# Kernel optimization log

Hardware: AMD Instinct MI355X
Metric: run time of the kernel (lower is better)

## Reference

```python
"""Hybrid bidirectional encoder trunk: 4 interleaved layers.

Layer i uses token mixer (i mod 2): 0 -> grouped Fourier mixing (FNet style),
1 -> windowed grouped-query attention with per-head sink logits, QK-norm and a
shared T5 relative-position bias. Every layer is followed by an expert-choice
SwiGLU mixture-of-experts channel mixer. Every sub-layer is pre-RMSNorm and is
modulated by adaLN shift / scale / gate computed from the conditioning vector c.

Inputs:  x (BATCH, SEQ, D_MODEL) float32, c (BATCH, D_MODEL) float32, weights.
Output:  (BATCH, SEQ, D_MODEL).
"""
import math
import jax, jax.numpy as jnp
from jax import lax

D_MODEL = 1024
BATCH = 2
SEQ = 8192
DEPTH = 4

N_MIXERS = 2
FOURIER_GROUPS = 4
GROUP_DIM = D_MODEL // FOURIER_GROUPS
HEAD_DIM = 64
N_HEADS = D_MODEL // HEAD_DIM
N_KV_HEADS = N_HEADS // 4
GQA_GROUP = N_HEADS // N_KV_HEADS
WINDOW = 128
BLOCK = 128
N_BUCKETS = 32
MAX_DISTANCE = 128
N_EXPERTS = 16
CAPACITY_FACTOR = 2
D_EXPERT = 2 * D_MODEL
EPS = 1e-6
NEG_INF = -1e30
N_FOURIER_LAYERS = (DEPTH + 1) // 2
N_ATTN_LAYERS = DEPTH // 2


def rms_norm(x, gain):
    xf = x.astype(jnp.float32)
    y = xf * lax.rsqrt(jnp.mean(xf * xf, axis=-1, keepdims=True) + EPS)
    return (y * gain.astype(jnp.float32)).astype(x.dtype)


def modulate(x, gain, shift, scale):
    return rms_norm(x, gain) * (1 + scale[:, None, :]) + shift[:, None, :]


def t5_buckets(rel):
    half = N_BUCKETS // 2
    max_exact = half // 2
    ret = jnp.where(rel > 0, half, 0)
    n = jnp.abs(rel)
    nf = jnp.maximum(n, 1).astype(jnp.float32)
    large = max_exact + (jnp.log(nf / max_exact) / math.log(MAX_DISTANCE / max_exact)
                         * (half - max_exact)).astype(jnp.int32)
    large = jnp.minimum(large, half - 1)
    return ret + jnp.where(n < max_exact, n, large)


def fourier_mix(h, w_out):
    B, S, D = h.shape
    hg = h.astype(jnp.float32).reshape(B, S, FOURIER_GROUPS, GROUP_DIM)
    mixed = jnp.fft.fft2(hg, axes=(1, 3), norm="ortho").real
    return mixed.reshape(B, S, D).astype(h.dtype) @ w_out


def windowed_gqa(h, w_qkv, w_out, q_gain, k_gain, sink, rel_bias):
    B, S, D = h.shape
    nb = S // BLOCK
    qkv = h @ w_qkv
    q, k, v = jnp.split(qkv, [N_HEADS * HEAD_DIM, (N_HEADS + N_KV_HEADS) * HEAD_DIM], axis=-1)
    q = rms_norm(q.reshape(B, S, N_HEADS, HEAD_DIM), q_gain)
    k = rms_norm(k.reshape(B, S, N_KV_HEADS, HEAD_DIM), k_gain)
    v = v.reshape(B, S, N_KV_HEADS, HEAD_DIM)
    qb = q.reshape(B, nb, BLOCK, N_KV_HEADS, GQA_GROUP, HEAD_DIM)

    def band(t):
        tp = jnp.pad(t, ((0, 0), (BLOCK, BLOCK), (0, 0), (0, 0)))
        tp = tp.reshape(B, nb + 2, BLOCK, N_KV_HEADS, HEAD_DIM)
        return jnp.concatenate([tp[:, :-2], tp[:, 1:-1], tp[:, 2:]], axis=2)

    kb, vb = band(k), band(v)
    scores = jnp.einsum('bnqhgd,bnjhd->bnhgqj', qb, kb).astype(jnp.float32) * (HEAD_DIM ** -0.5)

    q_off = jnp.arange(BLOCK)
    k_off = jnp.arange(3 * BLOCK) - BLOCK
    rel = k_off[None, :] - q_off[:, None]
    bias = rel_bias.astype(jnp.float32)[t5_buckets(rel)]
    bias = jnp.transpose(bias, (2, 0, 1)).reshape(N_KV_HEADS, GQA_GROUP, BLOCK, 3 * BLOCK)
    key_pos = jnp.arange(nb)[:, None] * BLOCK + k_off[None, :]
    valid = (jnp.abs(rel) <= WINDOW)[None] & ((key_pos >= 0) & (key_pos < S))[:, None, :]
    scores = jnp.where(valid[None, :, None, None], scores + bias, NEG_INF)

    sink_l = sink.astype(jnp.float32).reshape(N_KV_HEADS, GQA_GROUP)[None, None, :, :, None, None]
    m = jnp.maximum(scores.max(axis=-1, keepdims=True), sink_l)
    p = jnp.exp(scores - m)
    probs = (p / (p.sum(axis=-1, keepdims=True) + jnp.exp(sink_l - m))).astype(h.dtype)
    out = jnp.einsum('bnhgqj,bnjhd->bnqhgd', probs, vb).reshape(B, S, D)
    return out @ w_out


def ec_moe(h, w_router, w_gate, w_up, w_down):
    B, S, D = h.shape
    cap = CAPACITY_FACTOR * S // N_EXPERTS
    logits = jnp.einsum('bsd,de->bse', h, w_router).astype(jnp.float32)
    affinity = jax.nn.softmax(logits, axis=-1)
    gate, idx = lax.top_k(jnp.swapaxes(affinity, 1, 2), cap)
    xin = jax.vmap(lambda hb, ib: hb[ib])(h, idx)
    g = jnp.einsum('becd,edf->becf', xin, w_gate)
    u = jnp.einsum('becd,edf->becf', xin, w_up)
    y = jnp.einsum('becf,efd->becd', jax.nn.silu(g) * u, w_down)
    y = y * gate[..., None].astype(y.dtype)
    flat_idx = (idx + jnp.arange(B)[:, None, None] * S).reshape(-1)
    out = jnp.zeros((B * S, D), dtype=y.dtype).at[flat_idx].add(y.reshape(-1, D))
    return out.reshape(B, S, D)


def setup_inputs(seed: int = 0) -> dict:
    key = jax.random.key(seed)
    ks = jax.random.split(key, 20)
    D, F, E = D_MODEL, D_EXPERT, N_EXPERTS
    QKV = (N_HEADS + 2 * N_KV_HEADS) * HEAD_DIM
    nrm = jax.random.normal
    f32 = jnp.float32
    return {
        "x": nrm(ks[0], (BATCH, SEQ, D), f32),
        "c": nrm(ks[1], (BATCH, D), f32),
        "w_ada": nrm(ks[2], (DEPTH, D, 6 * D), f32) * (0.5 * D ** -0.5),
        "b_ada": nrm(ks[3], (DEPTH, 6 * D), f32) * 0.01,
        "norm_mix": 1.0 + 0.02 * nrm(ks[4], (DEPTH, D), f32),
        "norm_ffn": 1.0 + 0.02 * nrm(ks[5], (DEPTH, D), f32),
        "w_fourier_out": nrm(ks[6], (N_FOURIER_LAYERS, D, D), f32) * D ** -0.5,
        "w_qkv": nrm(ks[7], (N_ATTN_LAYERS, D, QKV), f32) * D ** -0.5,
        "w_attn_out": nrm(ks[8], (N_ATTN_LAYERS, N_HEADS * HEAD_DIM, D), f32) * (N_HEADS * HEAD_DIM) ** -0.5,
        "q_gain": 1.0 + 0.02 * nrm(ks[9], (N_ATTN_LAYERS, HEAD_DIM), f32),
        "k_gain": 1.0 + 0.02 * nrm(ks[10], (N_ATTN_LAYERS, HEAD_DIM), f32),
        "sink": nrm(ks[11], (N_ATTN_LAYERS, N_HEADS), f32),
        "rel_bias": 0.5 * nrm(ks[12], (N_BUCKETS, N_HEADS), f32),
        "w_router": nrm(ks[13], (DEPTH, D, E), f32) * D ** -0.5,
        "w_gate": nrm(ks[14], (DEPTH, E, D, F), f32) * D ** -0.5,
        "w_up": nrm(ks[15], (DEPTH, E, D, F), f32) * D ** -0.5,
        "w_down": nrm(ks[16], (DEPTH, E, F, D), f32) * F ** -0.5,
    }


def reference(x, c, w_ada, b_ada, norm_mix, norm_ffn, w_fourier_out, w_qkv, w_attn_out,
              q_gain, k_gain, sink, rel_bias, w_router, w_gate, w_up, w_down):
    c_act = jax.nn.silu(c)
    for layer in range(DEPTH):
        mod = c_act @ w_ada[layer] + b_ada[layer]
        sh1, sc1, g1, sh2, sc2, g2 = jnp.split(mod, 6, axis=-1)
        h = modulate(x, norm_mix[layer], sh1, sc1)
        j = layer // N_MIXERS
        if layer % N_MIXERS == 0:
            y = fourier_mix(h, w_fourier_out[j])
        else:
            y = windowed_gqa(h, w_qkv[j], w_attn_out[j], q_gain[j], k_gain[j], sink[j], rel_bias)
        x = x + g1[:, None, :] * y
        h = modulate(x, norm_ffn[layer], sh2, sc2)
        x = x + g2[:, None, :] * ec_moe(h, w_router[layer], w_gate[layer], w_up[layer], w_down[layer])
    return x
```

## Files before the change

### kernel.hip

```cpp
#include <hip/hip_runtime.h>
#include <math.h>
#include <stdint.h>
#include <stdio.h>

namespace pg8 {
#define PG8_LAS __attribute__((address_space(3)))
typedef unsigned short bf16_t;
typedef short bf16x8 __attribute__((ext_vector_type(8)));
typedef float f32x4 __attribute__((ext_vector_type(4)));
typedef unsigned u32x4 __attribute__((ext_vector_type(4)));
constexpr int BM = 256, BK = 64, HALF = 128, HTB = HALF * BK * 2  , STAGE_BYTES = 8 * HTB, NXCD = 8;

__host__ __device__ __forceinline__ int lds_byte(int r, int c) { const int st = (r >> 4) * 2 + (c >> 5), rr = r & 15, cc = c & 31, ob = rr * 64 + cc * 2; return st * 1024 + (ob ^ (((ob >> 9) & 1) << 5)); }
__host__ __device__ __forceinline__ void stage_rc(int b, int& R, int& C) { const int st = b / 1024, sb = b % 1024, swz = sb ^ (((sb >> 9) & 1) << 5); R = (st >> 1) * 16 + swz / 64; C = (st & 1) * 32 + (swz % 64) / 2; }
__host__ __device__ __forceinline__ int perm32(int rho) { const int n = rho >> 4, i = rho & 15; return 8 * (i >> 2) + 4 * n + (i & 3); }

struct Unit { const char* A; const char* B; int pm, pn; };

__device__ __forceinline__ bool tile_of(int i, int G, int c, int nM, int nN, int wgm, int& tm, int& tn) {
    const int nwg = nM * nN; const long L = (long)i * G + c; if (L >= nwg) return false;
    int wgid = (int)L; { const int q = nwg / NXCD, r = nwg % NXCD, xcd = wgid % NXCD, off = wgid / NXCD; wgid = (xcd < r ? xcd * (q + 1) : r * (q + 1) + (xcd - r) * q) + off; }
    const int nig = wgm * nN, gid = wgid / nig, fm = gid * wgm, gsz = (nM - fm) < wgm ? (nM - fm) : wgm;
    tm = fm + ((wgid % nig) % gsz); tn = (wgid % nig) / gsz; return true;
}

__device__ __forceinline__ unsigned cvt_pk_bf16(float lo, float hi) { unsigned r; asm volatile("v_cvt_pk_bf16_f32 %0, %1, %2" : "=v"(r) : "v"(lo), "v"(hi)); return r; }

template <class Epi, class Sched, int K, int lda, int ldb, bool ALIGN_EPI = true, bool SP2 = true>
__device__ __forceinline__ void gemm_phase(PG8_LAS unsigned char* lds, const Sched& S, const Epi& E) {
    int tid_l = threadIdx.x; asm volatile("" : "+v"(tid_l));
    const int tid = tid_l, wid = __builtin_amdgcn_readfirstlane(tid >> 6), lane = tid & 63, wr = wid >> 2, wc = wid & 3, fr = lane & 15, fq = lane >> 4;
    const int nt = K / BK;
    unsigned voffA[2], voffB[2];
#pragma unroll
    for (int i = 0; i < 2; ++i) { int R, C; stage_rc(tid * 16 + i * 8192, R, C); const int Rb = Epi::PERM ? ((R & ~31) + perm32(R & 31)) : R;
        voffA[i] = (unsigned)(R * lda + C) * 2u; voffB[i] = (unsigned)(Rb * ldb + C) * 2u; }
    const size_t kstep = (size_t)(BK * 2);
    const size_t hstepA = (size_t)HALF * lda * 2, hstepB = (size_t)HALF * ldb * 2;
    const unsigned ldsw = (unsigned)wid * 1024u;
    const int aoff = lds_byte(wr * 64 + fr, fq * 8), boff = lds_byte(wc * 32 + fr, fq * 8);
#define PG8_SA(b, h) (((b) * 2 + (h)) * HTB)
#define PG8_SB(b, h) ((4 + (b) * 2 + (h)) * HTB)
#define PG8_STAGE(bufoff, gbase, voff) do { _Pragma("unroll") for (int _i = 0; _i < 2; ++_i) \
        __builtin_amdgcn_global_load_lds((const unsigned*)((const char*)(gbase) + (voff)[_i]), (PG8_LAS unsigned*)(lds + (bufoff) + ldsw + _i * 8192), 16, 0, 0); } while (0)
#define PG8_LDA(dst, b, h) do { _Pragma("unroll") for (int m = 0; m < 4; ++m) _Pragma("unroll") for (int k = 0; k < 2; ++k) dst[m][k] = *(const PG8_LAS bf16x8*)(lds + PG8_SA(b, h) + aoff + m * 2048 + k * 1024); } while (0)
#define PG8_LDB(dst, b, h) do { _Pragma("unroll") for (int n = 0; n < 2; ++n) _Pragma("unroll") for (int k = 0; k < 2; ++k) dst[n][k] = *(const PG8_LAS bf16x8*)(lds + PG8_SB(b, h) + boff + n * 2048 + k * 1024); } while (0)
#define PG8_MMA(ai, bj, At, Bt) do { __builtin_amdgcn_s_setprio(1); _Pragma("unroll") for (int m = 0; m < 4; ++m) _Pragma("unroll") for (int n = 0; n < 2; ++n) _Pragma("unroll") for (int k = 0; k < 2; ++k) \
        acc[ai][bj][m][n] = __builtin_amdgcn_mfma_f32_16x16x32_bf16(Bt[n][k], At[m][k], acc[ai][bj][m][n], 0, 0, 0); __builtin_amdgcn_s_setprio(0); } while (0)
#define PG8_WAIT_V(n) asm volatile("s_waitcnt vmcnt(" #n ")" ::: "memory")
#define PG8_WAIT_L(n) asm volatile("s_waitcnt lgkmcnt(" #n ")" ::: "memory")
#define PG8_BAR __builtin_amdgcn_s_barrier()
#define PG8_SCHED __builtin_amdgcn_sched_barrier(0)
    Unit cur, nxt; int ui = 0;
    if (!S.next(0, cur)) return;
    f32x4 acc[2][2][4][2];
#pragma unroll
    for (int a = 0; a < 2; ++a)
#pragma unroll
        for (int b = 0; b < 2; ++b)
#pragma unroll
            for (int m = 0; m < 4; ++m)
#pragma unroll
                for (int n = 0; n < 2; ++n) acc[a][b][m][n] = (f32x4){0.f, 0.f, 0.f, 0.f};
    bf16x8 At[4][2], B0[2][2], B1[2][2];
    const char* cA = cur.A; const char* cB = cur.B;
    if constexpr (SP2) {
        PG8_STAGE(PG8_SB(0, 0), cB, voffB); PG8_STAGE(PG8_SB(0, 1), cB + hstepB, voffB); PG8_STAGE(PG8_SA(0, 0), cA, voffA); PG8_STAGE(PG8_SA(0, 1), cA + hstepA, voffA);
        if (wr == 1) PG8_BAR;
        PG8_WAIT_V(2); PG8_BAR;
        PG8_STAGE(PG8_SB(1, 0), cB + kstep, voffB); PG8_STAGE(PG8_SA(1, 0), cA + kstep, voffA); PG8_STAGE(PG8_SB(1, 1), cB + hstepB + kstep, voffB);
        PG8_WAIT_V(6); PG8_BAR;
    } else {
        PG8_STAGE(PG8_SB(0, 0), cB, voffB); PG8_STAGE(PG8_SA(0, 0), cA, voffA); PG8_STAGE(PG8_SB(0, 1), cB + hstepB, voffB); PG8_STAGE(PG8_SA(0, 1), cA + hstepA, voffA);
        if (wr == 1) PG8_BAR;
        PG8_WAIT_V(4); PG8_BAR;
        PG8_STAGE(PG8_SB(1, 0), cB + kstep, voffB); PG8_STAGE(PG8_SA(1, 0), cA + kstep, voffA); PG8_STAGE(PG8_SB(1, 1), cB + hstepB + kstep, voffB);
        PG8_WAIT_V(6); PG8_BAR;
    }
    for (;;) {
        const bool has_next = S.next(ui + 1, nxt);
        const char* nA = has_next ? nxt.A : cA; const char* nB = has_next ? nxt.B : cB;
        for (int t = 0; t < nt; t += 2) {
            const bool last = (t == nt - 2);
            const char* a1 = cA + (size_t)(t + 1) * kstep;
            const char* a2 = last ? nA : cA + (size_t)(t + 2) * kstep; const char* b2 = last ? nB : cB + (size_t)(t + 2) * kstep;
            const char* a3 = a2 + kstep; const char* b3 = b2 + kstep;
            if constexpr (SP2) {
            PG8_LDB(B0, 0, 0); PG8_LDB(B1, 0, 1); PG8_SCHED; PG8_LDA(At, 0, 0); PG8_STAGE(PG8_SA(1, 1), a1 + hstepA, voffA);
            PG8_WAIT_V(8); PG8_WAIT_L(0); PG8_BAR; PG8_MMA(0, 0, At, B0); PG8_MMA(0, 1, At, B1); PG8_BAR; PG8_SCHED;
            PG8_LDA(At, 0, 1); PG8_STAGE(PG8_SB(0, 0), b2, voffB); PG8_STAGE(PG8_SB(0, 1), b2 + hstepB, voffB); PG8_STAGE(PG8_SA(0, 0), a2, voffA);
            PG8_WAIT_V(8); PG8_WAIT_L(0); PG8_BAR; PG8_MMA(1, 0, At, B0); PG8_MMA(1, 1, At, B1); PG8_BAR; PG8_SCHED;
            PG8_LDB(B0, 1, 0); PG8_LDB(B1, 1, 1); PG8_SCHED; PG8_LDA(At, 1, 0); PG8_STAGE(PG8_SA(0, 1), a2 + hstepA, voffA);
            PG8_WAIT_V(8); PG8_WAIT_L(0); PG8_BAR; PG8_MMA(0, 0, At, B0); PG8_MMA(0, 1, At, B1); PG8_BAR; PG8_SCHED;
            PG8_LDA(At, 1, 1); PG8_STAGE(PG8_SB(1, 0), b3, voffB); PG8_STAGE(PG8_SB(1, 1), b3 + hstepB, voffB); PG8_STAGE(PG8_SA(1, 0), a3, voffA);
            PG8_WAIT_V(8); PG8_WAIT_L(0); PG8_BAR; PG8_MMA(1, 0, At, B0); PG8_MMA(1, 1, At, B1); PG8_BAR; PG8_SCHED;
            } else {
            PG8_LDB(B0, 0, 0); PG8_SCHED; PG8_LDA(At, 0, 0); PG8_STAGE(PG8_SA(1, 1), a1 + hstepA, voffA);
            PG8_WAIT_L(8); PG8_BAR; PG8_WAIT_L(0); PG8_MMA(0, 0, At, B0); PG8_BAR; PG8_SCHED;
            PG8_LDB(B1, 0, 1); PG8_STAGE(PG8_SB(0, 0), b2, voffB);
            PG8_BAR; PG8_WAIT_L(0); PG8_MMA(0, 1, At, B1); PG8_BAR;
            PG8_LDA(At, 0, 1); PG8_STAGE(PG8_SA(0, 0), a2, voffA);
            PG8_BAR; PG8_WAIT_L(0); PG8_MMA(1, 0, At, B0); PG8_BAR; PG8_SCHED;
            PG8_STAGE(PG8_SB(0, 1), b2 + hstepB, voffB);
            PG8_WAIT_V(6); PG8_BAR; PG8_MMA(1, 1, At, B1); PG8_BAR;
            PG8_LDB(B0, 1, 0); PG8_SCHED; PG8_LDA(At, 1, 0); PG8_STAGE(PG8_SA(0, 1), a2 + hstepA, voffA);
            PG8_WAIT_L(8); PG8_BAR; PG8_WAIT_L(0); PG8_MMA(0, 0, At, B0); PG8_BAR; PG8_SCHED;
            PG8_LDB(B1, 1, 1); PG8_STAGE(PG8_SB(1, 0), b3, voffB);
            PG8_BAR; PG8_WAIT_L(0); PG8_MMA(0, 1, At, B1); PG8_BAR;
            PG8_LDA(At, 1, 1); PG8_STAGE(PG8_SA(1, 0), a3, voffA);
            PG8_BAR; PG8_WAIT_L(0); PG8_MMA(1, 0, At, B0); PG8_BAR; PG8_SCHED;
            PG8_STAGE(PG8_SB(1, 1), b3 + hstepB, voffB);
            PG8_WAIT_V(6); PG8_BAR; PG8_MMA(1, 1, At, B1); PG8_BAR;
            }
        }
        if constexpr (ALIGN_EPI) { if (wr == 0) PG8_BAR; }
        { int t2 = threadIdx.x; asm volatile("" : "+v"(t2)); const int l2 = t2 & 63; E(acc, cur, wr, wc, l2 & 15, l2 >> 4); }
        if constexpr (false) { E(acc, cur, wr, wc, fr, fq); }
        if (!has_next) break;
#pragma unroll
        for (int a = 0; a < 2; ++a)
#pragma unroll
            for (int b = 0; b < 2; ++b)
#pragma unroll
                for (int m = 0; m < 4; ++m)
#pragma unroll
                    for (int n = 0; n < 2; ++n) acc[a][b][m][n] = (f32x4){0.f, 0.f, 0.f, 0.f};
        cur = nxt; cA = nA; cB = nB; ++ui;
        if constexpr (ALIGN_EPI) { if (wr == 1) PG8_BAR; }
    }
    PG8_WAIT_V(0);
    if constexpr (!ALIGN_EPI) { if (wr == 0) PG8_BAR; }
    PG8_BAR;
    #undef PG8_SA
#undef PG8_SB
#undef PG8_STAGE
#undef PG8_LDA
#undef PG8_LDB
#undef PG8_MMA
#undef PG8_WAIT_V
#undef PG8_WAIT_L
#undef PG8_BAR
#undef PG8_SCHED
}

__device__ __forceinline__ float silu_f(float g) { return g * __builtin_amdgcn_rcpf(1.0f + __builtin_amdgcn_exp2f(-1.44269504f * g)); }
struct EpiSwiGLU { static constexpr bool PERM = true, AFTER_DRAIN = false; bf16_t* O; long long ldc;
    __device__ __forceinline__ void operator()(const f32x4 (&acc)[2][2][4][2], const Unit& u, int wr, int wc, int fr, int fq) const {
        const int row0 = u.pm * BM + wr * 64 + fr, col0 = u.pn * HALF + wc * 32 + 8 * fq;
#pragma unroll
        for (int ai = 0; ai < 2; ++ai)
#pragma unroll
            for (int m = 0; m < 4; ++m) { bf16_t* rowp = O + (size_t)(row0 + ai * HALF + m * 16) * ldc + col0;
                const f32x4 g0 = acc[ai][0][m][0], g1 = acc[ai][0][m][1], u0 = acc[ai][1][m][0], u1 = acc[ai][1][m][1];
                u32x4 w; w.x = cvt_pk_bf16(silu_f(g0[0]) * u0[0], silu_f(g0[1]) * u0[1]); w.y = cvt_pk_bf16(silu_f(g0[2]) * u0[2], silu_f(g0[3]) * u0[3]);
                w.z = cvt_pk_bf16(silu_f(g1[0]) * u1[0], silu_f(g1[1]) * u1[1]); w.w = cvt_pk_bf16(silu_f(g1[2]) * u1[2], silu_f(g1[3]) * u1[3]);
                *(u32x4*)rowp = w; }
    }
};
struct EpiBf16 { static constexpr bool PERM = true, AFTER_DRAIN = false; bf16_t* O; long long ldc; const float* rs; float scale; int coff;
    __device__ __forceinline__ void operator()(const f32x4 (&acc)[2][2][4][2], const Unit& u, int wr, int wc, int fr, int fq) const {
        const int row0 = u.pm * BM + wr * 64 + fr, col0 = coff + u.pn * BM + wc * 32 + 8 * fq;
#pragma unroll
        for (int ai = 0; ai < 2; ++ai)
#pragma unroll
            for (int m = 0; m < 4; ++m) { const int row = row0 + ai * HALF + m * 16; bf16_t* rowp = O + (size_t)row * ldc + col0; const float s = rs ? rs[row] : scale;
#pragma unroll
                for (int bj = 0; bj < 2; ++bj) { const f32x4 v0 = acc[ai][bj][m][0] * s, v1 = acc[ai][bj][m][1] * s;
                    u32x4 w; w.x = cvt_pk_bf16(v0[0], v0[1]); w.y = cvt_pk_bf16(v0[2], v0[3]); w.z = cvt_pk_bf16(v1[0], v1[1]); w.w = cvt_pk_bf16(v1[2], v1[3]);
                    *(u32x4*)(rowp + bj * HALF) = w; } }
    }
};
struct EpiResid { static constexpr bool PERM = false, AFTER_DRAIN = false; float* X; const float* g;
    __device__ __forceinline__ void operator()(const f32x4 (&acc)[2][2][4][2], const Unit& u, int wr, int wc, int fr, int fq) const {
        const int row0 = u.pm * BM + wr * 64 + fr, col0 = u.pn * BM + wc * 32 + 4 * fq;
        const float* gp = g + (size_t)((u.pm * BM) >> 13) * 6144 + col0;
        f32x4 gv[2][2];
#pragma unroll
        for (int bj = 0; bj < 2; ++bj)
#pragma unroll
            for (int n = 0; n < 2; ++n) gv[bj][n] = *(const f32x4*)(gp + bj * HALF + n * 16);
#pragma unroll
        for (int ai = 0; ai < 2; ++ai)
#pragma unroll
            for (int m = 0; m < 4; ++m) { float* rowp = X + (size_t)(row0 + ai * HALF + m * 16) * 1024 + col0;
#pragma unroll
                for (int bj = 0; bj < 2; ++bj)
#pragma unroll
                    for (int n = 0; n < 2; ++n) { f32x4* p = (f32x4*)(rowp + bj * HALF + n * 16); *p = *p + gv[bj][n] * acc[ai][bj][m][n]; } }
    }
};
struct EpiF32 { static constexpr bool PERM = false, AFTER_DRAIN = false; float* C; long long ldc;
    __device__ __forceinline__ void operator()(const f32x4 (&acc)[2][2][4][2], const Unit& u, int wr, int wc, int fr, int fq) const {
        const int row0 = u.pm * BM + wr * 64 + fr, col0 = u.pn * BM + wc * 32 + 4 * fq;
#pragma unroll
        for (int ai = 0; ai < 2; ++ai)
#pragma unroll
            for (int m = 0; m < 4; ++m) { float* rowp = C + (size_t)(row0 + ai * HALF + m * 16) * ldc + col0;
#pragma unroll
                for (int bj = 0; bj < 2; ++bj)
#pragma unroll
                    for (int n = 0; n < 2; ++n) *(f32x4*)(rowp + bj * HALF + n * 16) = acc[ai][bj][m][n]; }
    }
};
struct SchedPlain { const char* A; const char* B; size_t a_tile, b_tile; int nM, nN, G, c, wgm, pad;
    __device__ __forceinline__ bool next(int i, Unit& u) const { int tm, tn; if (!tile_of(i, G, c, nM, nN, wgm, tm, tn)) return false;
        u.pm = tm; u.pn = tn; u.A = A + (size_t)tm * a_tile; u.B = B + (size_t)tn * b_tile; return true; } };
struct SchedMoE { const char* A; const char* B; size_t a_tile, b_tile; int nN, G, c, pad;
    __device__ __forceinline__ bool next(int i, Unit& u) const { int tm, tn; if (!tile_of(i, G, c, 128, nN, 8, tm, tn)) return false;
        const int e = tm >> 3, b = (tm >> 2) & 1, r = tm & 3, pm = ((b * 16 + e) << 2) + r;
        u.pm = pm; u.pn = tn; u.A = A + (size_t)pm * a_tile; u.B = B + (size_t)(e * nN + tn) * b_tile; return true; } };
}

constexpr int D = 1024, NB = 2, S = 8192, DEPTH = 4, T = NB * S;
constexpr int NG = 4, GD = 256, HD = 64, NH = 16, NKV = 4, WIN = 128, NE = 16, CAP = 1024, DE = 2048, QKVN = 1536;
constexpr float EPS = 1e-6f;
constexpr int NWAVES = 8, NTHR = 512;

constexpr size_t MiB = 1u << 20;
constexpr size_t WS_CTL = 0, CTL_ZERO_BYTES = 1 * MiB;
constexpr size_t WS_MOD = 1 * MiB;
constexpr size_t WS_TAB = 2 * MiB;
constexpr size_t WS_MBT = 4 * MiB;
constexpr size_t WS_WQKV = 8 * MiB;
constexpr size_t WS_WAO = 14 * MiB;
constexpr size_t WS_WFO = 18 * MiB;
constexpr size_t WS_WFF = 22 * MiB;
constexpr size_t WS_CS = 30 * MiB;
constexpr size_t WS_AFF = 32 * MiB;
constexpr size_t WS_IDX = 33 * MiB;
constexpr size_t WS_GATE = 33 * MiB + 512 * 1024;
constexpr size_t WS_SLOT = 34 * MiB;
constexpr size_t WS_MISC = 35 * MiB;
constexpr size_t WS_PAR = 36 * MiB;
constexpr int PAR_NMIX = 0, PAR_NFFN = 4096, PAR_QG = 8192, PAR_KG = 8192 + 128, PAR_SINK = 8192 + 256, PAR_WR = 16384;
constexpr size_t WS_H = 64 * MiB;
constexpr size_t WS_XIN = 96 * MiB;
constexpr size_t WS_ACT = 160 * MiB;
constexpr size_t WS_Y = 288 * MiB;
constexpr size_t WS_QKV = 352 * MiB;
constexpr size_t WS_O = 400 * MiB;
constexpr size_t WS_TA = 432 * MiB;
constexpr size_t WS_YF = 464 * MiB;
constexpr size_t WS_PQ = 496 * MiB;
constexpr size_t WS_W1 = 576 * MiB;
constexpr size_t WS_W2 = 1088 * MiB;
constexpr size_t WS_GOLD = 1344 * MiB;
constexpr size_t WS_END = 1792 * MiB;
constexpr int CW_BAR = 4096;

constexpr int RING_BYTES = 133120;
constexpr int MISC_OFF = RING_BYTES;
constexpr int LDS_BYTES = 147456;

#define GAS __attribute__((address_space(1)))
#define LAS __attribute__((address_space(3)))
typedef unsigned short bf16;
typedef unsigned v4u __attribute__((ext_vector_type(4)));
typedef unsigned v2u __attribute__((ext_vector_type(2)));
typedef float f32x4 __attribute__((ext_vector_type(4)));
typedef short bf16x8 __attribute__((ext_vector_type(8)));
#define LDS_WAIT() asm volatile("s_waitcnt lgkmcnt(0)" ::: "memory")
#define VM_WAIT() asm volatile("s_waitcnt vmcnt(0)" ::: "memory")
__device__ __forceinline__ unsigned f2bf(float f) { unsigned u = __builtin_bit_cast(unsigned, f); return (u + 0x7fffu + ((u >> 16) & 1u)) >> 16; }
__device__ __forceinline__ unsigned pk2(float lo, float hi) { return f2bf(lo) | (f2bf(hi) << 16); }
__device__ __forceinline__ float bf_lo(unsigned w) { return __builtin_bit_cast(float, w << 16); }
__device__ __forceinline__ float bf_hi(unsigned w) { return __builtin_bit_cast(float, w & 0xffff0000u); }
__device__ __forceinline__ float shx(float v, int o, int lane) { return __builtin_bit_cast(float, __builtin_amdgcn_ds_bpermute((lane ^ o) << 2, __builtin_bit_cast(int, v))); }
__device__ __forceinline__ unsigned shl_from(unsigned v, int src_lane) { return (unsigned)__builtin_amdgcn_ds_bpermute((src_lane & 63) << 2, (int)v); }
__device__ __forceinline__ float wave_sum(float v, int lane) {
#pragma unroll
    for (int o = 1; o < 64; o <<= 1) v += shx(v, o, lane);
    return v;
}

#define XB_TMO      128
#define XB_XCNT(j)  (256  + 64 * (j))
#define XB_XSUB(j)  (1280 + 64 * (j))
#define XB_XGEN(j)  (2304 + 64 * (j))
#define XB_TOP      3328
#define XB_TOPGEN   3392
#define XCD_BAR_WORDS 3456
#define XB_SPIN_CAP (1u << 18)

__device__ __forceinline__ unsigned xb_ld(unsigned* p)              { return __hip_atomic_load(p, __ATOMIC_RELAXED, __HIP_MEMORY_SCOPE_AGENT); }
__device__ __forceinline__ unsigned xb_add(unsigned* p, unsigned v) { return __hip_atomic_fetch_add(p, v, __ATOMIC_RELAXED, __HIP_MEMORY_SCOPE_AGENT); }
__device__ __forceinline__ unsigned xb_xcc_id() { return (unsigned)__builtin_amdgcn_s_getreg((3 << 11) | 20) & 0xFu; }
#define XB_SPIN(cond, bar) do { unsigned _sp = 0; while (cond) { __builtin_amdgcn_s_sleep(1); \
    if ((++_sp & 255u) == 0u) { if (xb_ld(&(bar)[XB_TMO])) break; if (_sp > XB_SPIN_CAP) { atomicAdd(&(bar)[XB_TMO], 1u); break; } } } } while (0)

struct XcdBarrier {
    unsigned* bar; unsigned x;
    volatile LAS unsigned* st;
};

__device__ __forceinline__ XcdBarrier xcd_barrier_post(unsigned* bar, volatile LAS unsigned* st) {
    XcdBarrier b; b.bar = bar; b.x = xb_xcc_id(); b.st = st;
    if (threadIdx.x == 0) (void)xb_add(&bar[XB_XCNT(b.x)], 1u);
    return b;
}
__device__ __forceinline__ void xcd_barrier_complete(unsigned* bar, unsigned x, unsigned& nloc, unsigned& nx) {
    const unsigned G = gridDim.x * gridDim.y * gridDim.z;
    unsigned sum, cnt, mine, sp = 0u;
    for (;;) {
        sum = 0u; cnt = 0u; mine = 0u;
#pragma unroll
        for (unsigned j = 0; j < 16; ++j) { const unsigned c = xb_ld(&bar[XB_XCNT(j)]); sum += c; cnt += (c > 0u) ? 1u : 0u; mine = (j == x) ? c : mine; }
        if (sum == G) break;
        __builtin_amdgcn_s_sleep(1);
        if ((++sp & 255u) == 0u) { if (xb_ld(&bar[XB_TMO])) break; if (sp > XB_SPIN_CAP) { atomicAdd(&bar[XB_TMO], 1u); break; } }
    }
    nloc = mine > 0u ? mine : 1u; nx = cnt > 0u ? cnt : 1u;
}

__device__ __forceinline__ void xcd_barrier(const XcdBarrier& b) {
    asm volatile("s_waitcnt vmcnt(0)" ::: "memory");
    __syncthreads();
    if (threadIdx.x == 0) {
        unsigned* bar = b.bar;
        __builtin_amdgcn_s_waitcnt(0);
        unsigned nloc = b.st[0], nx = b.st[1];
        if (nloc == 0u) { xcd_barrier_complete(bar, b.x, nloc, nx); b.st[0] = nloc; b.st[1] = nx; }
        const unsigned old = xb_add(&bar[XB_XSUB(b.x)], 1u);
        const unsigned gen = old / nloc;
        if (old + 1u == (gen + 1u) * nloc) {
            __builtin_amdgcn_fence(__ATOMIC_RELEASE, "agent");
            asm volatile("s_waitcnt vmcnt(0)" ::: "memory");
            const unsigned og = xb_add(&bar[XB_TOP], 1u);
            const unsigned tg = og / nx;
            if (og + 1u == (tg + 1u) * nx) xb_add(&bar[XB_TOPGEN], 1u);
            else XB_SPIN(xb_ld(&bar[XB_TOPGEN]) == tg, bar);
            __builtin_amdgcn_fence(__ATOMIC_ACQUIRE, "agent");
            xb_add(&bar[XB_XGEN(b.x)], 1u);
            asm volatile("s_waitcnt vmcnt(0)" ::: "memory");
        } else {
            XB_SPIN(xb_ld(&bar[XB_XGEN(b.x)]) == gen, bar);
            __builtin_amdgcn_fence(__ATOMIC_ACQUIRE, "agent");
            asm volatile("s_waitcnt vmcnt(0)" ::: "memory");
        }
    }
    __syncthreads();
}


struct Params { const float* in[17]; float* out; unsigned char* ws; int ph_lo, ph_hi; };
enum { IN_X = 0, IN_C, IN_WADA, IN_BADA, IN_NMIX, IN_NFFN, IN_WFO, IN_WQKV, IN_WAO, IN_QG, IN_KG, IN_SINK, IN_RELB, IN_WR, IN_WG, IN_WU, IN_WD };
struct Frame { LAS unsigned char* lds; int tid, lane, wave, vcu, G; };

__device__ __forceinline__ void cvt_tile64(const float* __restrict__ src, int N, bf16* __restrict__ dst, int ldk, LAS float* scr, int lane, float scale) {
    f32x4 v[16];
    const int kr = lane >> 4, nc = (lane & 15) * 4;
#pragma unroll
    for (int i = 0; i < 16; ++i) v[i] = *(const GAS f32x4*)(src + (size_t)(4 * i + kr) * N + nc);
#pragma unroll
    for (int i = 0; i < 16; ++i) { LAS float* p = scr + (4 * i + kr) * 65 + nc; p[0] = v[i].x; p[1] = v[i].y; p[2] = v[i].z; p[3] = v[i].w; }
    LDS_WAIT(); asm volatile("" ::: "memory");
    const int c = lane & 7;
#pragma unroll
    for (int j = 0; j < 8; ++j) { const int n = (lane >> 3) + 8 * j; const LAS float* s = scr + (8 * c) * 65 + n;
        v4u o; o.x = pk2(s[0 * 65] * scale, s[1 * 65] * scale); o.y = pk2(s[2 * 65] * scale, s[3 * 65] * scale); o.z = pk2(s[4 * 65] * scale, s[5 * 65] * scale); o.w = pk2(s[6 * 65] * scale, s[7 * 65] * scale);
        *(GAS v4u*)(dst + (size_t)n * ldk + 8 * c) = o; }
    LDS_WAIT(); asm volatile("" ::: "memory");
}

__device__ __forceinline__ void cvt_moe_layer(const Params& p, Frame& F, int l, int w0, int nw) {
    LAS float* scr = (LAS float*)(F.lds + F.wave * 16640);
    bf16* W1 = (bf16*)(p.ws + WS_W1) + (size_t)l * NE * 4096 * 1024; bf16* W2 = (bf16*)(p.ws + WS_W2) + (size_t)l * NE * 1024 * 2048;
    const float* wg = p.in[IN_WG] + (size_t)l * NE * D * DE; const float* wu = p.in[IN_WU] + (size_t)l * NE * D * DE; const float* wd = p.in[IN_WD] + (size_t)l * NE * DE * D;
    for (int it = w0; it < 3 * 8192; it += nw) {
        const int kind = it >> 13, r = it & 8191;
        if (kind < 2) { const int e = r >> 9, kt = (r >> 5) & 15, ntile = r & 31; const int n0 = ntile * 64, k0 = kt * 64;
            const float* src = (kind ? wu : wg) + (size_t)e * D * DE + (size_t)k0 * DE + n0;
            bf16* dst = W1 + ((size_t)e * 4096 + (size_t)(n0 >> 7) * 256 + kind * 128 + (n0 & 127)) * 1024 + k0;
            cvt_tile64(src, DE, dst, 1024, scr, F.lane, 1.0f);
        } else { const int e = r >> 9, kt = (r >> 4) & 31, ntile = r & 15; const int n0 = ntile * 64, k0 = kt * 64;
            const float* src = wd + (size_t)e * DE * D + (size_t)k0 * D + n0;
            bf16* dst = W2 + ((size_t)e * 1024 + n0) * 2048 + k0;
            cvt_tile64(src, D, dst, 2048, scr, F.lane, 1.0f);
        }
    }
}

__device__ __forceinline__ void phase_ma(const Params& p, Frame& F, int l) {
    LAS float* wrp = (LAS float*)F.lds;
    const float* wr = (const float*)(p.ws + WS_PAR) + PAR_WR + (size_t)l * D * NE;
    for (int s = F.tid; s < D * NE; s += NTHR) { const int c = s >> 4, e = s & 15; wrp[(((e * 4 + (c >> 8)) * 4 + (c & 3)) << 6) + ((c & 255) >> 2)] = wr[s]; }
    __syncthreads();
    const float* mod = (const float*)(p.ws + WS_MOD) + (size_t)l * NB * 6 * D;
    const float* gain = (const float*)(p.ws + WS_PAR) + PAR_NFFN + l * D;
    const int gw = F.vcu * NWAVES + F.wave, NGW = F.G * NWAVES;
    const int b = (gw * 2) / NGW, wsub = gw - b * (NGW / 2), nsub = NGW / 2;
    f32x4 Av[4], Bv[4];
#pragma unroll
    for (int j = 0; j < 4; ++j) { const int c = 256 * j + 4 * F.lane; const f32x4 g = *(const f32x4*)(gain + c), sc = *(const f32x4*)(mod + b * 6 * D + 4 * D + c);
        Av[j] = g * (sc + 1.0f); Bv[j] = *(const f32x4*)(mod + b * 6 * D + 3 * D + c); }
    const float* x = p.out; bf16* H = (bf16*)(p.ws + WS_H); float* aff = (float*)(p.ws + WS_AFF);
    for (int s = wsub; s < S; s += nsub) {
        const int row = b * S + s;
        asm volatile("" ::: "memory");
        f32x4 h[4]; float ss = 0.f;
#pragma unroll
        for (int j = 0; j < 4; ++j) { h[j] = *(const GAS f32x4*)(x + (size_t)row * D + 256 * j + 4 * F.lane); ss += (h[j].x * h[j].x + h[j].y * h[j].y) + (h[j].z * h[j].z + h[j].w * h[j].w); }
        const float rstd = rsqrtf(wave_sum(ss, F.lane) * (1.0f / D) + EPS);
#pragma unroll
        for (int j = 0; j < 4; ++j) { h[j] = h[j] * rstd * Av[j] + Bv[j];
            v2u o; o.x = pk2(h[j].x, h[j].y); o.y = pk2(h[j].z, h[j].w); *(GAS v2u*)(H + (size_t)row * D + 256 * j + 4 * F.lane) = o; }
        float v[16];
#pragma unroll
        for (int e = 0; e < 16; ++e) { float a = 0.f;
#pragma unroll
            for (int j = 0; j < 4; ++j) { const LAS float* w = wrp + (((e * 4 + j) * 4) << 6) + F.lane; a += h[j].x * w[0] + h[j].y * w[64] + h[j].z * w[128] + h[j].w * w[192]; }
            v[e] = a; }
        float t8[8], t4[4], t2[2], t1;
        { const bool hi = (F.lane & 32) != 0;
#pragma unroll
          for (int i = 0; i < 8; ++i) { const float send = hi ? v[i] : v[i + 8], keep = hi ? v[i + 8] : v[i]; t8[i] = keep + shx(send, 32, F.lane); } }
        { const bool hi = (F.lane & 16) != 0;
#pragma unroll
          for (int i = 0; i < 4; ++i) { const float send = hi ? t8[i] : t8[i + 4], keep = hi ? t8[i + 4] : t8[i]; t4[i] = keep + shx(send, 16, F.lane); } }
        { const bool hi = (F.lane & 8) != 0;
#pragma unroll
          for (int i = 0; i < 2; ++i) { const float send = hi ? t4[i] : t4[i + 2], keep = hi ? t4[i + 2] : t4[i]; t2[i] = keep + shx(send, 8, F.lane); } }
        { const bool hi = (F.lane & 4) != 0; const float send = hi ? t2[0] : t2[1], keep = hi ? t2[1] : t2[0]; t1 = keep + shx(send, 4, F.lane); }
        t1 += shx(t1, 1, F.lane); t1 += shx(t1, 2, F.lane);
        float mx = t1;
#pragma unroll
        for (int o = 4; o < 64; o <<= 1) mx = fmaxf(mx, shx(mx, o, F.lane));
        const float pe = expf(t1 - mx); float sum = pe;
#pragma unroll
        for (int o = 4; o < 64; o <<= 1) sum += shx(sum, o, F.lane);
        const int e = ((F.lane >> 5) & 1) * 8 + ((F.lane >> 4) & 1) * 4 + ((F.lane >> 3) & 1) * 2 + ((F.lane >> 2) & 1);
        if ((F.lane & 3) == 0) aff[((size_t)b * NE + e) * S + s] = pe / sum;
    }
}

__device__ __forceinline__ void phase_mb(const Params& p, Frame& F) {
    LAS unsigned* hist = (LAS unsigned*)F.lds;
    LAS unsigned* ctl = hist + 256;
    LAS unsigned* wtot = hist + 320;
    const float* aff = (const float*)(p.ws + WS_AFF); int* idx = (int*)(p.ws + WS_IDX); float* gate = (float*)(p.ws + WS_GATE); int* slotmap = (int*)(p.ws + WS_SLOT);
    for (int z = F.vcu; z < NB * NE; z += F.G) {
        unsigned key[16];
#pragma unroll
        for (int q = 0; q < 4; ++q) { const v4u k4 = *(const GAS v4u*)(aff + (size_t)z * S + F.tid * 16 + 4 * q); key[4 * q] = k4.x; key[4 * q + 1] = k4.y; key[4 * q + 2] = k4.z; key[4 * q + 3] = k4.w; }
        unsigned prefix = 0u, need = CAP;
#pragma unroll
        for (int pass = 0; pass < 4; ++pass) {
            const int shift = 24 - 8 * pass;
            __syncthreads();
            if (F.tid < 256) hist[F.tid] = 0u;
            __syncthreads();
#pragma unroll
            for (int u = 0; u < 16; ++u) { const unsigned hi = (pass == 0) ? 0u : (key[u] >> ((shift + 8) & 31)); if (hi == prefix) atomicAdd((unsigned*)&hist[(key[u] >> shift) & 255u], 1u); }
            __syncthreads();
            if (F.wave == 0) {
                const unsigned h0 = hist[4 * F.lane], h1 = hist[4 * F.lane + 1], h2 = hist[4 * F.lane + 2], h3 = hist[4 * F.lane + 3];
                const unsigned tot = h0 + h1 + h2 + h3; unsigned suf = tot;
#pragma unroll
                for (int o = 1; o < 64; o <<= 1) { const unsigned t = shl_from(suf, F.lane + o); if (F.lane + o < 64) suf += t; }
                unsigned cum = suf - tot;
                if (cum < need && need <= cum + tot) {
                    unsigned d = 4 * F.lane + 3, c = h3;
                    if (cum + c < need) { cum += c; d = 4 * F.lane + 2; c = h2;
                        if (cum + c < need) { cum += c; d = 4 * F.lane + 1; c = h1;
                            if (cum + c < need) { cum += c; d = 4 * F.lane; c = h0; } } }
                    ctl[0] = (prefix << 8) | d; ctl[1] = need - cum; }
            }
            __syncthreads();
            prefix = ctl[0]; need = ctl[1];
        }
        unsigned cnt = 0u;
#pragma unroll
        for (int u = 0; u < 16; ++u) cnt += (key[u] > prefix ? 1u : 0u) + (key[u] == prefix ? 65536u : 0u);
        unsigned inc = cnt;
#pragma unroll
        for (int o = 1; o < 64; o <<= 1) { const unsigned t = shl_from(inc, F.lane - o); if (F.lane >= o) inc += t; }
        if (F.lane == 63) wtot[F.wave] = inc;
        __syncthreads();
        unsigned base = inc - cnt;
        for (int w = 0; w < F.wave; ++w) base += wtot[w];
        unsigned ng = base & 0xffffu, ne = base >> 16;
#pragma unroll
        for (int u = 0; u < 16; ++u) { const int i = F.tid * 16 + u; const bool gt = key[u] > prefix, eq = key[u] == prefix; const bool sel = gt || (eq && ne < need);
            const int slot = (int)(ng + (ne < need ? ne : need));
            if (sel) { idx[z * CAP + slot] = i; gate[z * CAP + slot] = __builtin_bit_cast(float, key[u]); }
            slotmap[(size_t)z * S + i] = sel ? slot : -1;
            ng += gt ? 1u : 0u; ne += eq ? 1u : 0u; }
        __syncthreads();
    }
}

__device__ __forceinline__ void phase_mc(const Params& p, Frame& F) {
    const int* idx = (const int*)(p.ws + WS_IDX); const bf16* H = (const bf16*)(p.ws + WS_H); bf16* X = (bf16*)(p.ws + WS_XIN);
    const int gw = F.vcu * NWAVES + F.wave, NGW = F.G * NWAVES;
    for (int d = gw; d < NB * NE * CAP; d += NGW) { const int z = d >> 10, b = z >> 4; const int src = b * S + idx[d];
        const GAS v4u* sp = (const GAS v4u*)(H + (size_t)src * D) + F.lane; GAS v4u* dp = (GAS v4u*)(X + (size_t)d * D) + F.lane;
        const v4u a = sp[0], c = sp[64]; dp[0] = a; dp[64] = c; }
}

__device__ __forceinline__ void phase_mf(const Params& p, Frame& F, int l) {
    const int* slotmap = (const int*)(p.ws + WS_SLOT); const bf16* Y = (const bf16*)(p.ws + WS_Y); float* x = p.out;
    const float* mod = (const float*)(p.ws + WS_MOD) + (size_t)l * NB * 6 * D;
    const int gw = F.vcu * NWAVES + F.wave, NGW = F.G * NWAVES;
    for (int row = gw; row < T; row += NGW) { const int b = row >> 13, s = row & (S - 1);
        int sl[16];
#pragma unroll
        for (int e = 0; e < 16; ++e) sl[e] = __builtin_amdgcn_readfirstlane(slotmap[((size_t)(b * NE + e)) * S + s]);
        float acc[16];
#pragma unroll
        for (int i = 0; i < 16; ++i) acc[i] = 0.f;
#pragma unroll
        for (int e = 0; e < 16; ++e) { if (sl[e] >= 0) { const GAS v4u* yp = (const GAS v4u*)(Y + ((size_t)(b * NE + e) * CAP + sl[e]) * D) + F.lane; const v4u a = yp[0], c = yp[64];
                acc[0] += bf_lo(a.x); acc[1] += bf_hi(a.x); acc[2] += bf_lo(a.y); acc[3] += bf_hi(a.y); acc[4] += bf_lo(a.z); acc[5] += bf_hi(a.z); acc[6] += bf_lo(a.w); acc[7] += bf_hi(a.w);
                acc[8] += bf_lo(c.x); acc[9] += bf_hi(c.x); acc[10] += bf_lo(c.y); acc[11] += bf_hi(c.y); acc[12] += bf_lo(c.z); acc[13] += bf_hi(c.z); acc[14] += bf_lo(c.w); acc[15] += bf_hi(c.w); } }
#pragma unroll
        for (int j = 0; j < 2; ++j) { const int c0 = 512 * j + 8 * F.lane; GAS f32x4* xp = (GAS f32x4*)(x + (size_t)row * D + c0); const f32x4* gp = (const f32x4*)(mod + b * 6 * D + 5 * D + c0);
            const f32x4 g0 = gp[0], g1 = gp[1]; f32x4 x0 = xp[0], x1 = xp[1];
            x0.x += g0.x * acc[8 * j + 0]; x0.y += g0.y * acc[8 * j + 1]; x0.z += g0.z * acc[8 * j + 2]; x0.w += g0.w * acc[8 * j + 3];
            x1.x += g1.x * acc[8 * j + 4]; x1.y += g1.y * acc[8 * j + 5]; x1.z += g1.z * acc[8 * j + 6]; x1.w += g1.w * acc[8 * j + 7];
            xp[0] = x0; xp[1] = x1; }
    }
}


#define MFMA16(a, b, c) __builtin_amdgcn_mfma_f32_16x16x32_bf16((a), (b), (c), 0, 0, 0)
typedef short s16x4 __attribute__((ext_vector_type(4)));
__device__ __forceinline__ unsigned lds_addr(LAS void* p) { return (unsigned)(size_t)p; }
__device__ __forceinline__ bf16x8 tr_frag(unsigned a0, unsigned a1) {
    s16x4 lo, hi;
    asm volatile("ds_read_b64_tr_b16 %0, %2\n\tds_read_b64_tr_b16 %1, %3\n\ts_waitcnt lgkmcnt(0)" : "=&v"(lo), "=&v"(hi) : "v"(a0), "v"(a1) : "memory");
    return __builtin_shufflevector(lo, hi, 0, 1, 2, 3, 4, 5, 6, 7);
}
__device__ __forceinline__ void tr_frag4(unsigned a0, unsigned a1, unsigned a2, unsigned a3, unsigned a4, unsigned a5, unsigned a6, unsigned a7, bf16x8& f0, bf16x8& f1, bf16x8& f2, bf16x8& f3) {
    s16x4 r0, r1, r2, r3, r4, r5, r6, r7;
    asm volatile("ds_read_b64_tr_b16 %0, %8\n\tds_read_b64_tr_b16 %1, %9\n\tds_read_b64_tr_b16 %2, %10\n\tds_read_b64_tr_b16 %3, %11\n\t"
                 "ds_read_b64_tr_b16 %4, %12\n\tds_read_b64_tr_b16 %5, %13\n\tds_read_b64_tr_b16 %6, %14\n\tds_read_b64_tr_b16 %7, %15\n\ts_waitcnt lgkmcnt(0)"
                 : "=&v"(r0), "=&v"(r1), "=&v"(r2), "=&v"(r3), "=&v"(r4), "=&v"(r5), "=&v"(r6), "=&v"(r7)
                 : "v"(a0), "v"(a1), "v"(a2), "v"(a3), "v"(a4), "v"(a5), "v"(a6), "v"(a7) : "memory");
    f0 = __builtin_shufflevector(r0, r1, 0, 1, 2, 3, 4, 5, 6, 7); f1 = __builtin_shufflevector(r2, r3, 0, 1, 2, 3, 4, 5, 6, 7);
    f2 = __builtin_shufflevector(r4, r5, 0, 1, 2, 3, 4, 5, 6, 7); f3 = __builtin_shufflevector(r6, r7, 0, 1, 2, 3, 4, 5, 6, 7);
}
__device__ __forceinline__ unsigned off_b(unsigned row, unsigned ch) { return 256u * row + 16u * (ch ^ (((row & 3u) << 2) | ((row >> 2) & 3u))); }
__device__ __forceinline__ unsigned tr_read_addr_16(unsigned lane, unsigned c, unsigned ks, unsigned t) {
    const unsigned g = lane >> 4, q = (lane & 15) >> 2, pp = lane & 3;
    return off_b(32 * ks + 8 * g + 4 * t + q, 2 * c + (pp >> 1)) + 8 * (pp & 1);
}

__device__ __forceinline__ void phase_aa(const Params& p, Frame& F, int l) {
    const float* mod = (const float*)(p.ws + WS_MOD) + (size_t)l * NB * 6 * D; const float* gain = (const float*)(p.ws + WS_PAR) + PAR_NMIX + l * D;
    const int gw = F.vcu * NWAVES + F.wave, NGW = F.G * NWAVES;
    const int b = (gw * 2) / NGW, wsub = gw - b * (NGW / 2), nsub = NGW / 2;
    f32x4 Av[4], Bv[4];
#pragma unroll
    for (int j = 0; j < 4; ++j) { const int c = 256 * j + 4 * F.lane; const f32x4 g = *(const f32x4*)(gain + c), sc = *(const f32x4*)(mod + b * 6 * D + 1 * D + c);
        Av[j] = g * (sc + 1.0f); Bv[j] = *(const f32x4*)(mod + b * 6 * D + 0 * D + c); }
    const float* x = p.out; bf16* H = (bf16*)(p.ws + WS_H);
    for (int s = wsub; s < S; s += nsub) {
        const int row = b * S + s;
        asm volatile("" ::: "memory");
        f32x4 h[4]; float ss = 0.f;
#pragma unroll
        for (int j = 0; j < 4; ++j) { h[j] = *(const GAS f32x4*)(x + (size_t)row * D + 256 * j + 4 * F.lane); ss += (h[j].x * h[j].x + h[j].y * h[j].y) + (h[j].z * h[j].z + h[j].w * h[j].w); }
        const float rstd = rsqrtf(wave_sum(ss, F.lane) * (1.0f / D) + EPS);
#pragma unroll
        for (int j = 0; j < 4; ++j) { h[j] = h[j] * rstd * Av[j] + Bv[j];
            v2u o; o.x = pk2(h[j].x, h[j].y); o.y = pk2(h[j].z, h[j].w); *(GAS v2u*)(H + (size_t)row * D + 256 * j + 4 * F.lane) = o; }
    }
}

constexpr int AT_KP = 144, AT_VP = 160;
constexpr int AT_KOFF = 0, AT_VOFF = 384 * AT_KP, AT_BOFF = AT_VOFF + 384 * AT_VP;
__device__ __forceinline__ void phase_ac(const Params& p, Frame& F, int l) {
    const int jl = l >> 1;
    const bf16* QKV = (const bf16*)(p.ws + WS_QKV); bf16* O = (bf16*)(p.ws + WS_O);
    const float* biasrel = (const float*)(p.ws + WS_TAB);
    const float* par = (const float*)(p.ws + WS_PAR); const float* qg = par + PAR_QG + jl * HD; const float* kg = par + PAR_KG + jl * HD; const float* sink = par + PAR_SINK + jl * NH;
    LAS unsigned char* Kimg = F.lds + AT_KOFF; LAS unsigned char* Vimg = F.lds + AT_VOFF; LAS float* btab = (LAS float*)(F.lds + AT_BOFF);
    const int lane = F.lane, g4 = lane >> 4, ql = lane & 15;
    const int hq = F.wave >> 1, th = F.wave & 1;
    constexpr float LOG2E = 1.44269504f;
    for (int U = F.vcu; U < NB * 64 * NKV; U += F.G) {
        const int b = U >> 8, n = (U >> 2) & 63, kvh = U & 3, h = kvh * 4 + hq;
        __syncthreads();
        { const int part = F.tid & 7; f32x4 kg0 = *(const f32x4*)(kg + part * 8), kg1 = *(const f32x4*)(kg + part * 8 + 4);
#pragma unroll
          for (int i = 0; i < 6; ++i) { const int row = (F.tid >> 3) + 64 * i; const int kpos = n * 128 - 128 + row; const bool ok = (kpos >= 0) && (kpos < S);
              v4u kq = (v4u){0u, 0u, 0u, 0u}, vq = (v4u){0u, 0u, 0u, 0u};
              if (ok) { const bf16* base = QKV + ((size_t)b * S + kpos) * QKVN + NH * HD + kvh * HD + part * 8; kq = *(const GAS v4u*)base; vq = *(const GAS v4u*)(base + NKV * HD); }
              float f[8] = {bf_lo(kq.x), bf_hi(kq.x), bf_lo(kq.y), bf_hi(kq.y), bf_lo(kq.z), bf_hi(kq.z), bf_lo(kq.w), bf_hi(kq.w)};
              float ss = 0.f;
#pragma unroll
              for (int e = 0; e < 8; ++e) ss += f[e] * f[e];
              ss += shx(ss, 1, F.lane); ss += shx(ss, 2, F.lane); ss += shx(ss, 4, F.lane);
              const float r = rsqrtf(ss * (1.0f / HD) + EPS);
              v4u ko; ko.x = pk2(f[0] * r * kg0.x, f[1] * r * kg0.y); ko.y = pk2(f[2] * r * kg0.z, f[3] * r * kg0.w); ko.z = pk2(f[4] * r * kg1.x, f[5] * r * kg1.y); ko.w = pk2(f[6] * r * kg1.z, f[7] * r * kg1.w);
              *(LAS v4u*)(Kimg + row * AT_KP + part * 16) = ko; *(LAS v4u*)(Vimg + row * AT_VP + part * 16) = vq; } }
        for (int i = F.tid; i < 4 * 257; i += NTHR) { const int gg = i / 257, r = i - gg * 257; btab[gg * 260 + r] = biasrel[(kvh * 4 + gg) * 257 + r]; }
        __syncthreads();
        const float sk = sink[h] * LOG2E;
        const LAS float* bt = btab + hq * 260;
        const unsigned vbase = lds_addr(Vimg) + (unsigned)(((lane & 15) >> 2) * AT_VP + (lane & 3) * 8);
        f32x4 qa[2][2];
#pragma unroll
        for (int ds = 0; ds < 2; ++ds) { qa[ds][0] = *(const f32x4*)(qg + 32 * ds + 8 * g4); qa[ds][1] = *(const f32x4*)(qg + 32 * ds + 8 * g4 + 4); }
#pragma unroll 1
        for (int qh = 0; qh < 2; ++qh) {
            bf16x8 qf[2][2];
#pragma unroll
            for (int q2 = 0; q2 < 2; ++q2) { const int tok = n * 128 + th * 64 + 32 * qh + 16 * q2 + ql; const bf16* qp = QKV + ((size_t)b * S + tok) * QKVN + h * HD + 8 * g4;
                const v4u w0 = *(const GAS v4u*)qp, w1 = *(const GAS v4u*)(qp + 32);
                float f[16] = {bf_lo(w0.x), bf_hi(w0.x), bf_lo(w0.y), bf_hi(w0.y), bf_lo(w0.z), bf_hi(w0.z), bf_lo(w0.w), bf_hi(w0.w), bf_lo(w1.x), bf_hi(w1.x), bf_lo(w1.y), bf_hi(w1.y), bf_lo(w1.z), bf_hi(w1.z), bf_lo(w1.w), bf_hi(w1.w)};
                float ss = 0.f;
#pragma unroll
                for (int e = 0; e < 16; ++e) ss += f[e] * f[e];
                ss += shx(ss, 16, F.lane); ss += shx(ss, 32, F.lane);
                const float r = rsqrtf(ss * (1.0f / HD) + EPS) * (0.125f * LOG2E);
#pragma unroll
                for (int ds = 0; ds < 2; ++ds) { v4u o; o.x = pk2(f[8 * ds + 0] * r * qa[ds][0].x, f[8 * ds + 1] * r * qa[ds][0].y); o.y = pk2(f[8 * ds + 2] * r * qa[ds][0].z, f[8 * ds + 3] * r * qa[ds][0].w);
                    o.z = pk2(f[8 * ds + 4] * r * qa[ds][1].x, f[8 * ds + 5] * r * qa[ds][1].y); o.w = pk2(f[8 * ds + 6] * r * qa[ds][1].z, f[8 * ds + 7] * r * qa[ds][1].w);
                    qf[q2][ds] = __builtin_bit_cast(bf16x8, o); } }
            float mrun[2], lrun[2]; f32x4 oacc[4][2];
#pragma unroll
            for (int q2 = 0; q2 < 2; ++q2) { mrun[q2] = sk; lrun[q2] = 0.f;
#pragma unroll
                for (int db = 0; db < 4; ++db) oacc[db][q2] = (f32x4){0.f, 0.f, 0.f, 0.f}; }
#pragma unroll 1
            for (int c = th; c < th + 5; ++c) {
                bf16x8 kf[4][2];
#pragma unroll
                for (int kb = 0; kb < 4; ++kb)
#pragma unroll
                    for (int ds = 0; ds < 2; ++ds) kf[kb][ds] = *(const LAS bf16x8*)(Kimg + (64 * c + 16 * kb + ql) * AT_KP + (32 * ds + 8 * g4) * 2);
                f32x4 sacc[4][2];
#pragma unroll
                for (int kb = 0; kb < 4; ++kb)
#pragma unroll
                    for (int q2 = 0; q2 < 2; ++q2) { f32x4 a = (f32x4){0.f, 0.f, 0.f, 0.f}; a = MFMA16(kf[kb][0], qf[q2][0], a); a = MFMA16(kf[kb][1], qf[q2][1], a); sacc[kb][q2] = a; }
                bf16x8 pf[2][2];
#pragma unroll
                for (int q2 = 0; q2 < 2; ++q2) { const int qoff = th * 64 + 32 * qh + 16 * q2 + ql;
                    float mx = -1e30f;
#pragma unroll
                    for (int kb = 0; kb < 4; ++kb)
#pragma unroll
                        for (int j = 0; j < 4; ++j) { const int koff = 64 * c + 16 * kb + 4 * g4 + j - 128; const int rel = koff - qoff; const int kpos = n * 128 + koff;
                            const bool ok = ((unsigned)(rel + 128) <= 256u) && (kpos >= 0) && (kpos < S);
                            const int bi = ok ? rel + 128 : 0;
                            const float sv = ok ? sacc[kb][q2][j] + bt[bi] : -1e30f; sacc[kb][q2][j] = sv; mx = fmaxf(mx, sv); }
                    mx = fmaxf(mx, shx(mx, 16, F.lane)); mx = fmaxf(mx, shx(mx, 32, F.lane));
                    const float mnew = fmaxf(mrun[q2], mx), alpha = __builtin_amdgcn_exp2f(mrun[q2] - mnew); mrun[q2] = mnew;
                    float ps = 0.f; float pv[4][4];
#pragma unroll
                    for (int kb = 0; kb < 4; ++kb)
#pragma unroll
                        for (int j = 0; j < 4; ++j) { pv[kb][j] = __builtin_amdgcn_exp2f(sacc[kb][q2][j] - mnew); ps += pv[kb][j]; }
                    lrun[q2] = lrun[q2] * alpha + ps;
#pragma unroll
                    for (int db = 0; db < 4; ++db) oacc[db][q2] = oacc[db][q2] * alpha;
#pragma unroll
                    for (int ks2 = 0; ks2 < 2; ++ks2) { v4u o; o.x = pk2(pv[2 * ks2][0], pv[2 * ks2][1]); o.y = pk2(pv[2 * ks2][2], pv[2 * ks2][3]); o.z = pk2(pv[2 * ks2 + 1][0], pv[2 * ks2 + 1][1]); o.w = pk2(pv[2 * ks2 + 1][2], pv[2 * ks2 + 1][3]);
                        pf[q2][ks2] = __builtin_bit_cast(bf16x8, o); } }
#pragma unroll
                for (int ks2 = 0; ks2 < 2; ++ks2)
#pragma unroll
                    for (int db = 0; db < 4; ++db) { const unsigned a0 = vbase + (unsigned)((64 * c + 32 * ks2 + 4 * g4) * AT_VP + 32 * db); const bf16x8 vf = tr_frag(a0, a0 + 16u * AT_VP);
                        oacc[db][0] = MFMA16(vf, pf[0][ks2], oacc[db][0]); oacc[db][1] = MFMA16(vf, pf[1][ks2], oacc[db][1]); }
            }
#pragma unroll
            for (int q2 = 0; q2 < 2; ++q2) { float lt = lrun[q2]; lt += shx(lt, 16, F.lane); lt += shx(lt, 32, F.lane); lt += __builtin_amdgcn_exp2f(sk - mrun[q2]);
                const float inv = 1.0f / lt; const int tok = n * 128 + th * 64 + 32 * qh + 16 * q2 + ql; bf16* op = O + ((size_t)b * S + tok) * D + h * HD + 4 * g4;
#pragma unroll
                for (int db = 0; db < 4; ++db) { const f32x4 v = oacc[db][q2] * inv; v2u o; o.x = pk2(v.x, v.y); o.y = pk2(v.z, v.w); *(GAS v2u*)(op + 16 * db) = o; } }
        }
    }
}

__device__ __forceinline__ void phase_fa(const Params& p, Frame& F, int l) {
    const float* mod = (const float*)(p.ws + WS_MOD) + (size_t)l * NB * 6 * D; const float* gain = (const float*)(p.ws + WS_PAR) + PAR_NMIX + l * D;
    const float* x = p.out; bf16* TA = (bf16*)(p.ws + WS_TA);
    const float* __restrict__ R64T = (const float*)(p.ws + WS_TAB + 65536);
    LAS unsigned short* hb = (LAS unsigned short*)F.lds;
    for (int U = F.vcu; U < NB * 128; U += F.G) {
        const int b = U >> 7, s2 = U & 127;
        __syncthreads();
        { f32x4 Av[4], Bv[4];
#pragma unroll
          for (int j = 0; j < 4; ++j) { const int c = 256 * j + 4 * F.lane; const f32x4 g = *(const f32x4*)(gain + c), sc = *(const f32x4*)(mod + b * 6 * D + 1 * D + c);
              Av[j] = g * (sc + 1.0f); Bv[j] = *(const f32x4*)(mod + b * 6 * D + 0 * D + c); }
          for (int r8 = 0; r8 < 8; ++r8) { const int s1 = F.wave * 8 + r8; const int row = b * S + 128 * s1 + s2;
              f32x4 h[4]; float ss = 0.f;
#pragma unroll
              for (int j = 0; j < 4; ++j) { h[j] = *(const GAS f32x4*)(x + (size_t)row * D + 256 * j + 4 * F.lane); ss += (h[j].x * h[j].x + h[j].y * h[j].y) + (h[j].z * h[j].z + h[j].w * h[j].w); }
              const float rstd = rsqrtf(wave_sum(ss, F.lane) * (1.0f / D) + EPS);
#pragma unroll
              for (int j = 0; j < 4; ++j) { h[j] = h[j] * rstd * Av[j] + Bv[j];
                  v2u o; o.x = pk2(h[j].x, h[j].y); o.y = pk2(h[j].z, h[j].w); *(LAS v2u*)(hb + s1 * 1024 + 256 * j + 4 * F.lane) = o; } } }
        __syncthreads();
        for (int pass = 0; pass < 2; ++pass) {
            const int col = F.tid + 512 * pass;
            float ev[32], ov[32];
            ev[0] = __builtin_bit_cast(float, (unsigned)hb[col] << 16); ov[0] = __builtin_bit_cast(float, (unsigned)hb[32 * 1024 + col] << 16);
#pragma unroll
            for (int s = 1; s < 32; ++s) { const float a = __builtin_bit_cast(float, (unsigned)hb[s * 1024 + col] << 16), c2 = __builtin_bit_cast(float, (unsigned)hb[(64 - s) * 1024 + col] << 16); ev[s] = a + c2; ov[s] = a - c2; }
            bf16* tb = TA + (size_t)b * 32 * 2 * 128 * 1024 + (size_t)s2 * 1024 + col;
#pragma unroll 1
            for (int r = 0; r <= 32; ++r) { const float* __restrict__ cr = R64T + r * 32; float a = ev[0] + ((r & 1) ? -ov[0] : ov[0]);
#pragma unroll
                for (int s = 1; s < 32; ++s) a += ev[s] * cr[s];
                const int uh = (r == 0) ? 0 : (r == 32 ? 1 : 2 * r);
                tb[(size_t)uh * 128 * 1024] = (bf16)f2bf(a); }
#pragma unroll 1
            for (int r = 33; r < 64; ++r) { const float* __restrict__ cr = R64T + r * 32; float a = 0.f;
#pragma unroll
                for (int s = 1; s < 32; ++s) a += ov[s] * cr[s];
                tb[(size_t)(2 * (r - 32) + 1) * 128 * 1024] = (bf16)f2bf(a); }
        }
    }
}

__device__ __forceinline__ void phase_fb(const Params& p, Frame& F) {
    const bf16* TA = (const bf16*)(p.ws + WS_TA); const bf16* MBT = (const bf16*)(p.ws + WS_MBT); bf16* YF = (bf16*)(p.ws + WS_YF); float* Yr4096 = (float*)(p.ws + WS_MISC + 8192);
    const int lane = F.lane, g4 = lane >> 4, ql = lane & 15;
    for (int U = F.vcu; U < NB * 32 * 4; U += F.G) {
        const int b = U >> 7, u = (U >> 2) & 31, cq = U & 3;
        __syncthreads();
        const bf16* src = TA + ((size_t)(b * 32 + u) * 256) * 1024 + cq * 256;
#pragma unroll 4
        for (int i = 0; i < 16; ++i) { const int q = F.tid + 512 * i, row = q >> 5, c32 = q & 31;
            const v4u v = *(const GAS v4u*)(src + (size_t)row * 1024 + c32 * 8);
            *(LAS v4u*)(F.lds + (c32 >> 4) * 65536 + off_b(row, c32 & 15)) = v; }
        __syncthreads();
        f32x4 acc[16][2];
#pragma unroll
        for (int cb = 0; cb < 16; ++cb) { acc[cb][0] = (f32x4){0.f, 0.f, 0.f, 0.f}; acc[cb][1] = (f32x4){0.f, 0.f, 0.f, 0.f}; }
        const bf16* mrow = MBT + ((size_t)u * 256 + 32 * F.wave + ql) * 256 + 8 * g4;
        const unsigned lbase = lds_addr(F.lds);
#pragma unroll 1
        for (int ks = 0; ks < 8; ++ks) {
            const bf16x8 m0 = *(const GAS bf16x8*)(mrow + 32 * ks), m1 = *(const GAS bf16x8*)(mrow + 16 * 256 + 32 * ks);
#pragma unroll
            for (int c4 = 0; c4 < 4; ++c4) { bf16x8 f0, f1, f2, f3; unsigned a[8];
#pragma unroll
                for (int i = 0; i < 4; ++i) { const int cb = 4 * c4 + i; a[2 * i] = lbase + (cb >> 3) * 65536 + tr_read_addr_16(lane, cb & 7, ks, 0); a[2 * i + 1] = lbase + (cb >> 3) * 65536 + tr_read_addr_16(lane, cb & 7, ks, 1); }
                tr_frag4(a[0], a[1], a[2], a[3], a[4], a[5], a[6], a[7], f0, f1, f2, f3);
                acc[4 * c4 + 0][0] = MFMA16(f0, m0, acc[4 * c4 + 0][0]); acc[4 * c4 + 0][1] = MFMA16(f0, m1, acc[4 * c4 + 0][1]);
                acc[4 * c4 + 1][0] = MFMA16(f1, m0, acc[4 * c4 + 1][0]); acc[4 * c4 + 1][1] = MFMA16(f1, m1, acc[4 * c4 + 1][1]);
                acc[4 * c4 + 2][0] = MFMA16(f2, m0, acc[4 * c4 + 2][0]); acc[4 * c4 + 2][1] = MFMA16(f2, m1, acc[4 * c4 + 2][1]);
                acc[4 * c4 + 3][0] = MFMA16(f3, m0, acc[4 * c4 + 3][0]); acc[4 * c4 + 3][1] = MFMA16(f3, m1, acc[4 * c4 + 3][1]); }
        }
#pragma unroll
        for (int mb = 0; mb < 2; ++mb) { const int o = 32 * F.wave + 16 * mb + ql, ri = o >> 7, jj = o & 127;
            bf16* yp = YF + (((size_t)(b * 4096 + u * 128 + jj)) * 2 + ri) * 1024 + cq * 256 + 4 * g4;
#pragma unroll
            for (int cb = 0; cb < 16; ++cb) { const f32x4 v = acc[cb][mb]; v2u w; w.x = pk2(v.x, v.y); w.y = pk2(v.z, v.w); *(GAS v2u*)(yp + 16 * cb) = w; } }
        if (u == 0 && F.tid < 256) {
            const int col = F.tid; const LAS unsigned char* img = F.lds + (col >> 7) * 65536; const int cc = col & 127; float a = 0.f;
            for (int s2 = 0; s2 < 128; ++s2) { const unsigned short hv = *(const LAS unsigned short*)(img + off_b(s2, cc >> 3) + 2 * (cc & 7)); const float v = __builtin_bit_cast(float, (unsigned)hv << 16); a += (s2 & 1) ? -v : v; }
            Yr4096[b * 1024 + cq * 256 + col] = a; }
    }
}

__device__ __forceinline__ void phase_fd(const Params& p, Frame& F, int l) {
    const float* mod = (const float*)(p.ws + WS_MOD) + (size_t)l * NB * 6 * D; const float* PQ = (const float*)(p.ws + WS_PQ); const float* y4096 = (const float*)(p.ws + WS_MISC);
    float* x = p.out;
    const int gw = F.vcu * NWAVES + F.wave, NGW = F.G * NWAVES;
    for (int row = gw; row < T; row += NGW) { const int b = row >> 13, k = row & (S - 1), m = k & 63, q = k >> 6;
        int r; float sg = 1.0f; bool special = false;
        if (m >= 1 && m <= 31) { r = m * 128 + q; }
        else if (m >= 33) { const int kp = S - k; r = (kp & 63) * 128 + (kp >> 6); sg = -1.0f; }
        else if (m == 0) { if (q <= 63) r = q; else if (q == 64) { r = 0; special = true; } else { r = 128 - q; sg = -1.0f; } }
        else { if (q <= 63) r = 64 + q; else { r = 64 + (127 - q); sg = -1.0f; } }
        const float* P = PQ + ((size_t)(b * 4096 + r)) * 2048;
#pragma unroll
        for (int j = 0; j < 4; ++j) { const int c = 256 * j + 4 * F.lane; f32x4 y;
            if (special) y = *(const f32x4*)(y4096 + b * 1024 + c); else y = *(const GAS f32x4*)(P + c) + *(const GAS f32x4*)(P + 1024 + c) * sg;
            GAS f32x4* xp = (GAS f32x4*)(x + (size_t)row * D + c); const f32x4 g = *(const f32x4*)(mod + b * 6 * D + 2 * D + c); *xp = *xp + g * y; }
    }
}
__device__ __forceinline__ void fc_extra(const Params& p, Frame& F, int l) {
    const float* Yr = (const float*)(p.ws + WS_MISC + 8192); float* y4096 = (float*)(p.ws + WS_MISC); const bf16* W = (const bf16*)(p.ws + WS_WFF) + (size_t)(l >> 1) * 2048 * 1024;
    const int gw = F.vcu * NWAVES + F.wave, NGW = F.G * NWAVES;
    for (int o = gw; o < NB * 1024; o += NGW) { const int b = o >> 10, j = o & 1023; float a = 0.f;
#pragma unroll
        for (int i = 0; i < 2; ++i) { const int c = 512 * i + 8 * F.lane; const v4u w = *(const GAS v4u*)(W + (size_t)j * 1024 + c); const f32x4 y0 = *(const GAS f32x4*)(Yr + b * 1024 + c), y1 = *(const GAS f32x4*)(Yr + b * 1024 + c + 4);
            a += y0.x * bf_lo(w.x) + y0.y * bf_hi(w.x) + y0.z * bf_lo(w.y) + y0.w * bf_hi(w.y) + y1.x * bf_lo(w.z) + y1.y * bf_hi(w.z) + y1.z * bf_lo(w.w) + y1.w * bf_hi(w.w); }
        a = wave_sum(a, F.lane); if (F.lane == 0) y4096[o] = a; }
}

__device__ __forceinline__ void pro_small(const Params& p, Frame& F) {
    const int gt = F.vcu * NTHR + F.tid, NGT = F.G * NTHR;
    float* mod = (float*)(p.ws + WS_MOD);
    if (gt < DEPTH * 6 * D) { const int l = gt / (6 * D), j = gt - l * 6 * D; const float* w = p.in[IN_WADA] + (size_t)l * D * 6 * D + j; const float* c = p.in[IN_C];
        float a0 = 0.f, a1 = 0.f;
#pragma unroll 8
        for (int i = 0; i < D; ++i) { const float wv = w[(size_t)i * 6 * D]; const float c0 = c[i], c1 = c[D + i]; a0 += c0 / (1.f + expf(-c0)) * wv; a1 += c1 / (1.f + expf(-c1)) * wv; }
        const float bb = p.in[IN_BADA][l * 6 * D + j];
        mod[((size_t)l * NB + 0) * 6 * D + j] = a0 + bb; mod[((size_t)l * NB + 1) * 6 * D + j] = a1 + bb; }
    { float* par = (float*)(p.ws + WS_PAR);
      for (int i = gt; i < 4096; i += NGT) { par[PAR_NMIX + i] = p.in[IN_NMIX][i]; par[PAR_NFFN + i] = p.in[IN_NFFN][i]; }
      for (int i = gt; i < 128; i += NGT) { par[PAR_QG + i] = p.in[IN_QG][i]; par[PAR_KG + i] = p.in[IN_KG][i]; }
      for (int i = gt; i < 32; i += NGT) par[PAR_SINK + i] = p.in[IN_SINK][i];
      for (int i = gt; i < DEPTH * D * NE; i += NGT) par[PAR_WR + i] = p.in[IN_WR][i]; }
    float* biasrel = (float*)(p.ws + WS_TAB); float* R64T = (float*)(p.ws + WS_TAB + 65536); bf16* MBT = (bf16*)(p.ws + WS_MBT); bf16* CS = (bf16*)(p.ws + WS_CS);
    for (int i = gt; i < NH * 257; i += NGT) { const int h = i / 257, r = i - h * 257, rel = r - 128, n = rel < 0 ? -rel : rel;
        int bk = (n < 8) ? n : 8 + (n >= 12) + (n >= 16) + (n >= 23) + (n >= 32) + (n >= 46) + (n >= 64) + (n >= 91);
        bk += (rel > 0) ? 16 : 0; biasrel[i] = p.in[IN_RELB][bk * NH + h] * 1.44269504f; }
    for (int i = gt; i < 64 * 32; i += NGT) { const int r = i >> 5, s = i & 31; float sv, cv;
        if (r <= 32) { sincospif((float)((r * s) & 63) / 32.0f, &sv, &cv); R64T[i] = cv; } else { sincospif((float)(((r - 32) * s) & 63) / 32.0f, &sv, &cv); R64T[i] = -sv; } }
    for (int i = gt; i < 512 * 256; i += NGT) { const int rr = i >> 8, m = i & 255, cs = rr >> 8, nn = rr & 255; float sv, cv; sincospif((float)((nn * m) & 255) / 128.0f, &sv, &cv); CS[i] = (bf16)f2bf(cs ? sv : cv); }
    for (int i = gt; i < 32 * 256 * 256; i += NGT) { const int u = i >> 16, o = (i >> 8) & 255, K = i & 255, ri = o >> 7, j = o & 127, half = K >> 7, s2 = K & 127; float val = 0.f;
        if (u >= 1) { const int k = u + 64 * j; float sv, cv; sincospif((float)((s2 * k) & 8191) / 4096.0f, &sv, &cv);
            val = (ri == 0) ? (half == 0 ? cv : sv) : (half == 0 ? -sv : cv); }
        else { const int blk = j >> 6, k = (blk ? 32 : 0) + 64 * (j & 63); if (half == blk) { float sv, cv; sincospif((float)((s2 * k) & 8191) / 4096.0f, &sv, &cv); val = (ri == 0) ? cv : -sv; } }
        MBT[i] = (bf16)f2bf(val); }
}
__device__ __forceinline__ void pro_cvt_dense(const Params& p, Frame& F) {
    LAS float* scr = (LAS float*)(F.lds + F.wave * 16640);
    const int gw = F.vcu * NWAVES + F.wave, NGW = F.G * NWAVES;
    constexpr int I_QKV = 16 * 24, I_SQ = 16 * 16, NIT = 2 * I_QKV + 4 * I_SQ;
    for (int it = gw; it < NIT; it += NGW) {
        int r = it;
        if (r < 2 * I_QKV) { const int j = r / I_QKV; r -= j * I_QKV; const int kt = r / 24, ntile = r % 24;
            cvt_tile64(p.in[IN_WQKV] + (size_t)j * D * QKVN + (size_t)kt * 64 * QKVN + ntile * 64, QKVN, (bf16*)(p.ws + WS_WQKV) + ((size_t)j * QKVN + ntile * 64) * D + kt * 64, D, scr, F.lane, 1.0f); continue; }
        r -= 2 * I_QKV; const int which = r / (2 * I_SQ); r -= which * 2 * I_SQ; const int j = r / I_SQ; r -= j * I_SQ; const int kt = r >> 4, ntile = r & 15;
        const float* src = (which ? p.in[IN_WFO] : p.in[IN_WAO]) + (size_t)j * D * D + (size_t)kt * 64 * D + ntile * 64;
        bf16* dst = (bf16*)(p.ws + (which ? WS_WFO : WS_WAO)) + ((size_t)j * D + ntile * 64) * D + kt * 64;
        cvt_tile64(src, D, dst, D, scr, F.lane, 1.0f);
    }
}

namespace pg8 {
struct SchedFC { const char* A; const char* B; int G, c;
    __device__ __forceinline__ bool next(int i, Unit& u) const { int tm, tn; if (!tile_of(i, G, c, 32, 8, 8, tm, tn)) return false;
        u.pm = tm; u.pn = tn; u.A = A + (size_t)tm * (256 * 2048 * 2) + (tn >= 4 ? 2048 : 0); u.B = B + (size_t)tn * (256 * 1024 * 2); return true; } };
struct SchedFold { const char* A; const char* B; int G, c;
    __device__ __forceinline__ bool next(int i, Unit& u) const { const long L = (long)i * G + c; if (L >= 32) return false; const int g = (int)L & 3, tm = ((int)L >> 2) & 3, cs = (int)L >> 4;
        u.pm = tm + 4 * cs; u.pn = g; u.A = A + (size_t)tm * (256 * 1024 * 2) + g * 512; u.B = B + (size_t)cs * (256 * 256 * 2); return true; } };
}

constexpr int NPHASE = 1 + 10 * DEPTH;
__global__ void __launch_bounds__(NTHR, 2) mk_fwd(Params p) {
    extern __shared__ __attribute__((aligned(16))) unsigned char lds_raw[];
    Frame F; F.lds = (LAS unsigned char*)lds_raw;
    F.tid = threadIdx.x; F.lane = F.tid & 63; F.wave = __builtin_amdgcn_readfirstlane(F.tid >> 6);
    F.G = gridDim.x; { const int bx = blockIdx.x; F.vcu = (F.G % 8 == 0) ? (bx % 8) * (F.G / 8) + bx / 8 : bx; }
    volatile LAS unsigned* MISC = (volatile LAS unsigned*)(F.lds + MISC_OFF);
    if (F.tid < 32) MISC[F.tid] = 0u;
    __syncthreads();
    XcdBarrier bar = xcd_barrier_post((unsigned*)(p.ws + WS_CTL) + CW_BAR, MISC + 8);
    const int lo = p.ph_lo, hi = p.ph_hi;
#define IN(k) (lo <= (k) && (k) < hi)
#define SEAM(k) do { if (IN(k) && IN((k) + 1)) xcd_barrier(bar); } while (0)
#define RELAUNDER() do { int t_ = threadIdx.x; asm volatile("" : "+v"(t_)); F.tid = t_; F.lane = t_ & 63; } while (0)
#define PHASE_CTX() Params q; do { unsigned long long w_ = (unsigned long long)p.ws, o_ = (unsigned long long)p.out; asm volatile("" : "+s"(w_), "+s"(o_)); q.ws = (unsigned char*)w_; q.out = (float*)o_; RELAUNDER(); } while (0)

    if (IN(0)) {
        RELAUNDER(); pro_small(p, F);
        RELAUNDER(); pro_cvt_dense(p, F);
        const int gw = F.vcu * NWAVES + F.wave, NGW = F.G * NWAVES;
        for (int l = 0; l < DEPTH; ++l) { RELAUNDER(); cvt_moe_layer(p, F, l, gw, NGW); }
        __syncthreads();
    }
    SEAM(0);
    for (int l = 0; l < DEPTH; ++l) {
        const int base = 1 + 10 * l; const bool fourier = (l & 1) == 0; const int jl = l >> 1;
                if (IN(base + 0)) {
            PHASE_CTX();
            if (fourier) {
                phase_fa(q, F, l);
                __syncthreads();
                pg8::SchedFold Sc{(const char*)(q.ws + WS_WFO + (size_t)jl * D * D * 2), (const char*)(q.ws + WS_CS), F.G, F.vcu};
                pg8::EpiBf16 E{(bf16*)(q.ws + WS_WFF + (size_t)jl * 2048 * 1024 * 2), 1024, nullptr, 1.0f / 1448.15468787f, 0};
                pg8::gemm_phase<pg8::EpiBf16, pg8::SchedFold, 256, 1024, 256>(F.lds, Sc, E);
            } else phase_aa(q, F, l);
        }
        SEAM(base + 0);
        if (IN(base + 1)) {
            PHASE_CTX();
            if (fourier) phase_fb(q, F);
            else {
                pg8::SchedPlain Sc{(const char*)(q.ws + WS_H), (const char*)(q.ws + WS_WQKV + (size_t)jl * QKVN * D * 2), (size_t)256 * 1024 * 2, (size_t)256 * 1024 * 2, 64, 6, F.G, (int)blockIdx.x, 8, 0};
                pg8::EpiBf16 E{(bf16*)(q.ws + WS_QKV), QKVN, nullptr, 1.0f, 0};
                pg8::gemm_phase<pg8::EpiBf16, pg8::SchedPlain, 1024, 1024, 1024>(F.lds, Sc, E);
            }
        }
        SEAM(base + 1);
        if (IN(base + 2)) {
            PHASE_CTX();
            if (fourier) {
                pg8::SchedFC Sc{(const char*)(q.ws + WS_YF), (const char*)(q.ws + WS_WFF + (size_t)jl * 2048 * 1024 * 2), F.G, (int)blockIdx.x};
                pg8::EpiF32 E{(float*)(q.ws + WS_PQ), 2048};
                pg8::gemm_phase<pg8::EpiF32, pg8::SchedFC, 1024, 2048, 1024>(F.lds, Sc, E);
                RELAUNDER(); fc_extra(q, F, l);
            } else phase_ac(q, F, l);
        }
        SEAM(base + 2);
        if (IN(base + 3)) {
            PHASE_CTX();
            if (fourier) phase_fd(q, F, l);
            else {
                pg8::SchedPlain Sc{(const char*)(q.ws + WS_O), (const char*)(q.ws + WS_WAO + (size_t)jl * D * D * 2), (size_t)256 * 1024 * 2, (size_t)256 * 1024 * 2, 64, 4, F.G, (int)blockIdx.x, 8, 0};
                pg8::EpiResid E{q.out, (const float*)(q.ws + WS_MOD) + (size_t)l * NB * 6 * D + 2 * D};
                pg8::gemm_phase<pg8::EpiResid, pg8::SchedPlain, 1024, 1024, 1024>(F.lds, Sc, E);
            }
        }
        SEAM(base + 3);
        if (IN(base + 4)) { PHASE_CTX(); phase_ma(q, F, l); }
        SEAM(base + 4);
        if (IN(base + 5)) { PHASE_CTX(); phase_mb(q, F); }
        SEAM(base + 5);
        if (IN(base + 6)) { PHASE_CTX(); phase_mc(q, F); }
        SEAM(base + 6);
        if (IN(base + 7)) {
            PHASE_CTX();
            pg8::SchedMoE Sc{(const char*)(q.ws + WS_XIN), (const char*)(q.ws + WS_W1 + (size_t)l * NE * 4096 * 1024 * 2), (size_t)256 * 1024 * 2, (size_t)256 * 1024 * 2, 16, F.G, (int)blockIdx.x, 0};
            pg8::EpiSwiGLU E{(bf16*)(q.ws + WS_ACT), 2048};
            pg8::gemm_phase<pg8::EpiSwiGLU, pg8::SchedMoE, 1024, 1024, 1024>(F.lds, Sc, E);
        }
        SEAM(base + 7);
        if (IN(base + 8)) {
            PHASE_CTX();
            pg8::SchedMoE Sc{(const char*)(q.ws + WS_ACT), (const char*)(q.ws + WS_W2 + (size_t)l * NE * 1024 * 2048 * 2), (size_t)256 * 2048 * 2, (size_t)256 * 2048 * 2, 4, F.G, (int)blockIdx.x, 0};
            pg8::EpiBf16 E{(bf16*)(q.ws + WS_Y), 1024, (const float*)(q.ws + WS_GATE), 1.0f, 0};
            pg8::gemm_phase<pg8::EpiBf16, pg8::SchedMoE, 2048, 2048, 2048>(F.lds, Sc, E);
        }
        SEAM(base + 8);
        if (IN(base + 9)) { PHASE_CTX(); phase_mf(q, F, l); }
        SEAM(base + 9);
    }
#undef IN
#undef SEAM
}

#ifndef MK_MODE
#define MK_MODE 0
#endif
extern "C" void kernel_launch(void* const* d_in, const int* in_sizes, int n_in, void* d_out, int out_size, void* d_ws, size_t ws_size, hipStream_t stream) {
    static int grid = 0;
    if (grid == 0) {
        int dev = 0, cus = 0;
        if (n_in != 17 || ws_size < WS_END || hipGetDevice(&dev) != hipSuccess || hipDeviceGetAttribute(&cus, hipDeviceAttributeMultiprocessorCount, dev) != hipSuccess) { fprintf(stderr, "kernel_launch: bad arguments\n"); grid = -1; return; }
        if (hipFuncSetAttribute((const void*)mk_fwd, hipFuncAttributeMaxDynamicSharedMemorySize, LDS_BYTES) != hipSuccess) { fprintf(stderr, "kernel_launch: hipFuncSetAttribute failed\n"); grid = -1; return; }
        int per_cu = 0; (void)hipOccupancyMaxActiveBlocksPerMultiprocessor(&per_cu, (const void*)mk_fwd, NTHR, LDS_BYTES); (void)hipGetLastError();
        grid = cus;
    }
    if (grid < 0) return;
    Params P{}; for (int i = 0; i < 17; ++i) P.in[i] = (const float*)d_in[i]; P.out = (float*)d_out; P.ws = (unsigned char*)d_ws;
    (void)hipMemcpyAsync(d_out, d_in[0], (size_t)T * D * 4, hipMemcpyDeviceToDevice, stream);
#if MK_MODE == 0
    (void)hipMemsetAsync((char*)d_ws + WS_CTL, 0, CTL_ZERO_BYTES, stream);
    P.ph_lo = 0; P.ph_hi = NPHASE; hipLaunchKernelGGL(mk_fwd, dim3(grid), dim3(NTHR), LDS_BYTES, stream, P);
#else
    for (int ph = 0; ph < NPHASE; ++ph) { (void)hipMemsetAsync((char*)d_ws + WS_CTL, 0, CTL_ZERO_BYTES, stream); P.ph_lo = ph; P.ph_hi = ph + 1; hipLaunchKernelGGL(mk_fwd, dim3(grid), dim3(NTHR), LDS_BYTES, stream, P); }
#endif
}
```

Baseline: 3.546 ms.

## Fuse residual and norm phases, overlap MoE weight conversion with expert GEMM

The persistent megakernel's phases are restructured from ten per layer to nine. The Fourier residual add now happens inside the router phase, and the next layer's pre-mix RMSNorm/modulate is folded into the MoE combine phase. The input copy is removed in favour of reading x directly in layer 0. Per-layer MoE weight fp32-to-bf16 conversion is moved out of the prologue and interleaved with the previous layer's first expert GEMM, using double-buffered nontemporal loads and stores. The router now processes four rows per iteration, and a probe macro for duplicating phases is added. This gives more overlap and fewer grid barriers, at the cost of much more complex scheduling and higher register pressure.

```diff
diff --git a/kernel.hip b/kernel.hip
--- a/kernel.hip
+++ b/kernel.hip
@@ -205,8 +205,8 @@
 struct SchedPlain { const char* A; const char* B; size_t a_tile, b_tile; int nM, nN, G, c, wgm, pad;
     __device__ __forceinline__ bool next(int i, Unit& u) const { int tm, tn; if (!tile_of(i, G, c, nM, nN, wgm, tm, tn)) return false;
         u.pm = tm; u.pn = tn; u.A = A + (size_t)tm * a_tile; u.B = B + (size_t)tn * b_tile; return true; } };
-struct SchedMoE { const char* A; const char* B; size_t a_tile, b_tile; int nN, G, c, pad;
-    __device__ __forceinline__ bool next(int i, Unit& u) const { int tm, tn; if (!tile_of(i, G, c, 128, nN, 8, tm, tn)) return false;
+struct SchedMoE { const char* A; const char* B; size_t a_tile, b_tile; int nN, G, c, i0, cnt, pad;
+    __device__ __forceinline__ bool next(int i, Unit& u) const { int tm, tn; if (i >= cnt || !tile_of(i + i0, G, c, 128, nN, 8, tm, tn)) return false;
         const int e = tm >> 3, b = (tm >> 2) & 1, r = tm & 3, pm = ((b * 16 + e) << 2) + r;
         u.pm = pm; u.pn = tn; u.A = A + (size_t)pm * a_tile; u.B = B + (size_t)(e * nN + tn) * b_tile; return true; } };
 }
@@ -346,41 +346,52 @@
 enum { IN_X = 0, IN_C, IN_WADA, IN_BADA, IN_NMIX, IN_NFFN, IN_WFO, IN_WQKV, IN_WAO, IN_QG, IN_KG, IN_SINK, IN_RELB, IN_WR, IN_WG, IN_WU, IN_WD };
 struct Frame { LAS unsigned char* lds; int tid, lane, wave, vcu, G; };
 
-__device__ __forceinline__ void cvt_tile64(const float* __restrict__ src, int N, bf16* __restrict__ dst, int ldk, LAS float* scr, int lane, float scale) {
-    f32x4 v[16];
+struct CvtItem { const float* src; bf16* dst; int N, ldk; };
+__device__ __forceinline__ void cvt_load(const CvtItem& it, f32x4 (&v)[16], int lane) {
     const int kr = lane >> 4, nc = (lane & 15) * 4;
 #pragma unroll
-    for (int i = 0; i < 16; ++i) v[i] = *(const GAS f32x4*)(src + (size_t)(4 * i + kr) * N + nc);
+    for (int i = 0; i < 16; ++i) v[i] = __builtin_nontemporal_load((const GAS f32x4*)(it.src + (size_t)(4 * i + kr) * it.N + nc));
+}
+__device__ __forceinline__ void cvt_store(const CvtItem& it, const f32x4 (&v)[16], LAS float* scr, int lane) {
+    const int kr = lane >> 4, nc = (lane & 15) * 4;
 #pragma unroll
     for (int i = 0; i < 16; ++i) { LAS float* p = scr + (4 * i + kr) * 65 + nc; p[0] = v[i].x; p[1] = v[i].y; p[2] = v[i].z; p[3] = v[i].w; }
     LDS_WAIT(); asm volatile("" ::: "memory");
     const int c = lane & 7;
 #pragma unroll
     for (int j = 0; j < 8; ++j) { const int n = (lane >> 3) + 8 * j; const LAS float* s = scr + (8 * c) * 65 + n;
-        v4u o; o.x = pk2(s[0 * 65] * scale, s[1 * 65] * scale); o.y = pk2(s[2 * 65] * scale, s[3 * 65] * scale); o.z = pk2(s[4 * 65] * scale, s[5 * 65] * scale); o.w = pk2(s[6 * 65] * scale, s[7 * 65] * scale);
-        *(GAS v4u*)(dst + (size_t)n * ldk + 8 * c) = o; }
+        v4u o; o.x = pk2(s[0 * 65], s[1 * 65]); o.y = pk2(s[2 * 65], s[3 * 65]); o.z = pk2(s[4 * 65], s[5 * 65]); o.w = pk2(s[6 * 65], s[7 * 65]);
+        __builtin_nontemporal_store(o, (GAS v4u*)(it.dst + (size_t)n * it.ldk + 8 * c)); }
     LDS_WAIT(); asm volatile("" ::: "memory");
 }
 
-__device__ __forceinline__ void cvt_moe_layer(const Params& p, Frame& F, int l, int w0, int nw) {
+__device__ __forceinline__ CvtItem moe_item(const Params& p, int l, int it) {
+    bf16* W1 = (bf16*)(p.ws + WS_W1) + (size_t)l * NE * 4096 * 1024; bf16* W2 = (bf16*)(p.ws + WS_W2) + (size_t)l * NE * 1024 * 2048;
+    const int kind = it >> 13, r = it & 8191; CvtItem ci;
+    if (kind < 2) { const int e = r >> 9, kt = (r >> 5) & 15, ntile = r & 31; const int n0 = ntile * 64, k0 = kt * 64;
+        ci.src = (kind ? p.in[IN_WU] : p.in[IN_WG]) + (size_t)l * NE * D * DE + (size_t)e * D * DE + (size_t)k0 * DE + n0; ci.N = DE;
+        ci.dst = W1 + ((size_t)e * 4096 + (size_t)(n0 >> 7) * 256 + kind * 128 + (n0 & 127)) * 1024 + k0; ci.ldk = 1024;
+    } else { const int e = r >> 9, kt = (r >> 4) & 31, ntile = r & 15; const int n0 = ntile * 64, k0 = kt * 64;
+        ci.src = p.in[IN_WD] + (size_t)l * NE * DE * D + (size_t)e * DE * D + (size_t)k0 * D + n0; ci.N = D;
+        ci.dst = W2 + ((size_t)e * 1024 + n0) * 2048 + k0; ci.ldk = 2048; }
+    return ci;
+}
+__device__ __forceinline__ void cvt_moe_layer(const Params& p, Frame& F, int l, int w0, int nw, int iend) {
     LAS float* scr = (LAS float*)(F.lds + F.wave * 16640);
-    bf16* W1 = (bf16*)(p.ws + WS_W1) + (size_t)l * NE * 4096 * 1024; bf16* W2 = (bf16*)(p.ws + WS_W2) + (size_t)l * NE * 1024 * 2048;
-    const float* wg = p.in[IN_WG] + (size_t)l * NE * D * DE; const float* wu = p.in[IN_WU] + (size_t)l * NE * D * DE; const float* wd = p.in[IN_WD] + (size_t)l * NE * DE * D;
-    for (int it = w0; it < 3 * 8192; it += nw) {
-        const int kind = it >> 13, r = it & 8191;
-        if (kind < 2) { const int e = r >> 9, kt = (r >> 5) & 15, ntile = r & 31; const int n0 = ntile * 64, k0 = kt * 64;
-            const float* src = (kind ? wu : wg) + (size_t)e * D * DE + (size_t)k0 * DE + n0;
-            bf16* dst = W1 + ((size_t)e * 4096 + (size_t)(n0 >> 7) * 256 + kind * 128 + (n0 & 127)) * 1024 + k0;
-            cvt_tile64(src, DE, dst, 1024, scr, F.lane, 1.0f);
-        } else { const int e = r >> 9, kt = (r >> 4) & 31, ntile = r & 15; const int n0 = ntile * 64, k0 = kt * 64;
-            const float* src = wd + (size_t)e * DE * D + (size_t)k0 * D + n0;
-            bf16* dst = W2 + ((size_t)e * 1024 + n0) * 2048 + k0;
-            cvt_tile64(src, D, dst, 2048, scr, F.lane, 1.0f);
-        }
-    }
-}
-
-__device__ __forceinline__ void phase_ma(const Params& p, Frame& F, int l) {
+    if (w0 >= iend) return;
+    f32x4 va[16], vb[16];
+    CvtItem ca = moe_item(p, l, w0), cb = ca; cvt_load(ca, va, F.lane);
+    for (int it = w0; it < iend; it += 2 * nw) {
+        const bool hb = it + nw < iend;
+        if (hb) { cb = moe_item(p, l, it + nw); cvt_load(cb, vb, F.lane); }
+        cvt_store(ca, va, scr, F.lane);
+        const bool ha = it + 2 * nw < iend;
+        if (ha) { ca = moe_item(p, l, it + 2 * nw); cvt_load(ca, va, F.lane); }
+        if (hb) cvt_store(cb, vb, scr, F.lane);
+    }
+}
+
+__device__ __forceinline__ void phase_ma(const Params& p, Frame& F, int l, const bool fd, const float* xin) {
     LAS float* wrp = (LAS float*)F.lds;
     const float* wr = (const float*)(p.ws + WS_PAR) + PAR_WR + (size_t)l * D * NE;
     for (int s = F.tid; s < D * NE; s += NTHR) { const int c = s >> 4, e = s & 15; wrp[(((e * 4 + (c >> 8)) * 4 + (c & 3)) << 6) + ((c & 255) >> 2)] = wr[s]; }
@@ -393,43 +404,68 @@
 #pragma unroll
     for (int j = 0; j < 4; ++j) { const int c = 256 * j + 4 * F.lane; const f32x4 g = *(const f32x4*)(gain + c), sc = *(const f32x4*)(mod + b * 6 * D + 4 * D + c);
         Av[j] = g * (sc + 1.0f); Bv[j] = *(const f32x4*)(mod + b * 6 * D + 3 * D + c); }
-    const float* x = p.out; bf16* H = (bf16*)(p.ws + WS_H); float* aff = (float*)(p.ws + WS_AFF);
-    for (int s = wsub; s < S; s += nsub) {
-        const int row = b * S + s;
+    float* x = p.out; bf16* H = (bf16*)(p.ws + WS_H); float* aff = (float*)(p.ws + WS_AFF);
+    const float* PQ = (const float*)(p.ws + WS_PQ); const float* y4096 = (const float*)(p.ws + WS_MISC);
+    f32x4 G1[4];
+#pragma unroll
+    for (int j = 0; j < 4; ++j) G1[j] = fd ? *(const f32x4*)(mod + b * 6 * D + 2 * D + 256 * j + 4 * F.lane) : (f32x4){0.f, 0.f, 0.f, 0.f};
+    for (int s0 = wsub; s0 < S; s0 += 4 * nsub) {
         asm volatile("" ::: "memory");
-        f32x4 h[4]; float ss = 0.f;
-#pragma unroll
-        for (int j = 0; j < 4; ++j) { h[j] = *(const GAS f32x4*)(x + (size_t)row * D + 256 * j + 4 * F.lane); ss += (h[j].x * h[j].x + h[j].y * h[j].y) + (h[j].z * h[j].z + h[j].w * h[j].w); }
-        const float rstd = rsqrtf(wave_sum(ss, F.lane) * (1.0f / D) + EPS);
-#pragma unroll
-        for (int j = 0; j < 4; ++j) { h[j] = h[j] * rstd * Av[j] + Bv[j];
-            v2u o; o.x = pk2(h[j].x, h[j].y); o.y = pk2(h[j].z, h[j].w); *(GAS v2u*)(H + (size_t)row * D + 256 * j + 4 * F.lane) = o; }
-        float v[16];
-#pragma unroll
-        for (int e = 0; e < 16; ++e) { float a = 0.f;
-#pragma unroll
-            for (int j = 0; j < 4; ++j) { const LAS float* w = wrp + (((e * 4 + j) * 4) << 6) + F.lane; a += h[j].x * w[0] + h[j].y * w[64] + h[j].z * w[128] + h[j].w * w[192]; }
-            v[e] = a; }
-        float t8[8], t4[4], t2[2], t1;
-        { const bool hi = (F.lane & 32) != 0;
-#pragma unroll
-          for (int i = 0; i < 8; ++i) { const float send = hi ? v[i] : v[i + 8], keep = hi ? v[i + 8] : v[i]; t8[i] = keep + shx(send, 32, F.lane); } }
-        { const bool hi = (F.lane & 16) != 0;
-#pragma unroll
-          for (int i = 0; i < 4; ++i) { const float send = hi ? t8[i] : t8[i + 4], keep = hi ? t8[i + 4] : t8[i]; t4[i] = keep + shx(send, 16, F.lane); } }
-        { const bool hi = (F.lane & 8) != 0;
-#pragma unroll
-          for (int i = 0; i < 2; ++i) { const float send = hi ? t4[i] : t4[i + 2], keep = hi ? t4[i + 2] : t4[i]; t2[i] = keep + shx(send, 8, F.lane); } }
-        { const bool hi = (F.lane & 4) != 0; const float send = hi ? t2[0] : t2[1], keep = hi ? t2[1] : t2[0]; t1 = keep + shx(send, 4, F.lane); }
-        t1 += shx(t1, 1, F.lane); t1 += shx(t1, 2, F.lane);
-        float mx = t1;
-#pragma unroll
-        for (int o = 4; o < 64; o <<= 1) mx = fmaxf(mx, shx(mx, o, F.lane));
-        const float pe = expf(t1 - mx); float sum = pe;
-#pragma unroll
-        for (int o = 4; o < 64; o <<= 1) sum += shx(sum, o, F.lane);
-        const int e = ((F.lane >> 5) & 1) * 8 + ((F.lane >> 4) & 1) * 4 + ((F.lane >> 3) & 1) * 2 + ((F.lane >> 2) & 1);
-        if ((F.lane & 3) == 0) aff[((size_t)b * NE + e) * S + s] = pe / sum;
+        f32x4 h[4][4]; float rs[4];
+#pragma unroll
+        for (int r = 0; r < 4; ++r) { const int row = b * S + s0 + r * nsub; float ss = 0.f;
+            if (fd) { const int k = s0 + r * nsub, m = k & 63, qd = k >> 6; int rr; float sg = 1.0f; bool special = false;
+                if (m >= 1 && m <= 31) { rr = m * 128 + qd; }
+                else if (m >= 33) { const int kp = S - k; rr = (kp & 63) * 128 + (kp >> 6); sg = -1.0f; }
+                else if (m == 0) { if (qd <= 63) rr = qd; else if (qd == 64) { rr = 0; special = true; } else { rr = 128 - qd; sg = -1.0f; } }
+                else { if (qd <= 63) rr = 64 + qd; else { rr = 64 + (127 - qd); sg = -1.0f; } }
+                const float* P = PQ + ((size_t)(b * 4096 + rr)) * 2048;
+#pragma unroll
+                for (int j = 0; j < 4; ++j) { const int cc = 256 * j + 4 * F.lane; f32x4 y;
+                    if (special) y = *(const f32x4*)(y4096 + b * 1024 + cc); else y = *(const GAS f32x4*)(P + cc) + *(const GAS f32x4*)(P + 1024 + cc) * sg;
+                    const f32x4 xn = *(const GAS f32x4*)(xin + (size_t)row * D + cc) + G1[j] * y; *(GAS f32x4*)(x + (size_t)row * D + cc) = xn; h[r][j] = xn; } }
+#pragma unroll
+            for (int j = 0; j < 4; ++j) { if (!fd) h[r][j] = *(const GAS f32x4*)(x + (size_t)row * D + 256 * j + 4 * F.lane); ss += (h[r][j].x * h[r][j].x + h[r][j].y * h[r][j].y) + (h[r][j].z * h[r][j].z + h[r][j].w * h[r][j].w); }
+            rs[r] = ss; }
+#pragma unroll
+        for (int r = 0; r < 4; ++r) { const int row = b * S + s0 + r * nsub; const float rstd = rsqrtf(wave_sum(rs[r], F.lane) * (1.0f / D) + EPS);
+#pragma unroll
+            for (int j = 0; j < 4; ++j) { h[r][j] = h[r][j] * rstd * Av[j] + Bv[j];
+                v2u o; o.x = pk2(h[r][j].x, h[r][j].y); o.y = pk2(h[r][j].z, h[r][j].w); *(GAS v2u*)(H + (size_t)row * D + 256 * j + 4 * F.lane) = o; } }
+        float th2[4][2];
+#pragma unroll
+        for (int hh = 0; hh < 2; ++hh) {
+            asm volatile("" ::: "memory");
+            float v[4][8];
+#pragma unroll
+            for (int ei = 0; ei < 8; ++ei) { const int e = 8 * hh + ei; float a0 = 0.f, a1 = 0.f, a2 = 0.f, a3 = 0.f;
+#pragma unroll
+                for (int j = 0; j < 4; ++j) { const LAS float* w = wrp + (((e * 4 + j) * 4) << 6) + F.lane; const float w0 = w[0], w1 = w[64], w2 = w[128], w3 = w[192];
+                    a0 += h[0][j].x * w0 + h[0][j].y * w1 + h[0][j].z * w2 + h[0][j].w * w3; a1 += h[1][j].x * w0 + h[1][j].y * w1 + h[1][j].z * w2 + h[1][j].w * w3;
+                    a2 += h[2][j].x * w0 + h[2][j].y * w1 + h[2][j].z * w2 + h[2][j].w * w3; a3 += h[3][j].x * w0 + h[3][j].y * w1 + h[3][j].z * w2 + h[3][j].w * w3; }
+                v[0][ei] = a0; v[1][ei] = a1; v[2][ei] = a2; v[3][ei] = a3; }
+#pragma unroll
+            for (int r = 0; r < 4; ++r) { float t4[4], t2[2];
+                { const bool hi = (F.lane & 32) != 0;
+#pragma unroll
+                  for (int i = 0; i < 4; ++i) { const float send = hi ? v[r][i] : v[r][i + 4], keep = hi ? v[r][i + 4] : v[r][i]; t4[i] = keep + shx(send, 32, F.lane); } }
+                { const bool hi = (F.lane & 16) != 0;
+#pragma unroll
+                  for (int i = 0; i < 2; ++i) { const float send = hi ? t4[i] : t4[i + 2], keep = hi ? t4[i + 2] : t4[i]; t2[i] = keep + shx(send, 16, F.lane); } }
+                { const bool hi = (F.lane & 8) != 0; const float send = hi ? t2[0] : t2[1], keep = hi ? t2[1] : t2[0]; th2[r][hh] = keep + shx(send, 8, F.lane); } }
+        }
+#pragma unroll
+        for (int r = 0; r < 4; ++r) { float t1;
+            { const bool hi = (F.lane & 4) != 0; const float send = hi ? th2[r][0] : th2[r][1], keep = hi ? th2[r][1] : th2[r][0]; t1 = keep + shx(send, 4, F.lane); }
+            t1 += shx(t1, 1, F.lane); t1 += shx(t1, 2, F.lane);
+            float mx = t1;
+#pragma unroll
+            for (int o = 4; o < 64; o <<= 1) mx = fmaxf(mx, shx(mx, o, F.lane));
+            const float pe = expf(t1 - mx); float sum = pe;
+#pragma unroll
+            for (int o = 4; o < 64; o <<= 1) sum += shx(sum, o, F.lane);
+            const int e = ((F.lane >> 2) & 1) * 8 + ((F.lane >> 5) & 1) * 4 + ((F.lane >> 4) & 1) * 2 + ((F.lane >> 3) & 1);
+            if ((F.lane & 3) == 0) aff[((size_t)b * NE + e) * S + s0 + r * nsub] = pe / sum; }
     }
 }
 
@@ -498,10 +534,13 @@
 }
 
 __device__ __forceinline__ void phase_mf(const Params& p, Frame& F, int l) {
-    const int* slotmap = (const int*)(p.ws + WS_SLOT); const bf16* Y = (const bf16*)(p.ws + WS_Y); float* x = p.out;
+    const int* slotmap = (const int*)(p.ws + WS_SLOT); const bf16* Y = (const bf16*)(p.ws + WS_Y); float* x = p.out; bf16* H = (bf16*)(p.ws + WS_H);
     const float* mod = (const float*)(p.ws + WS_MOD) + (size_t)l * NB * 6 * D;
+    const bool nxt = (l + 1 < DEPTH);
+    const float* modn = mod + NB * 6 * D; const float* gainn = (const float*)(p.ws + WS_PAR) + PAR_NMIX + (l + 1) * D;
     const int gw = F.vcu * NWAVES + F.wave, NGW = F.G * NWAVES;
-    for (int row = gw; row < T; row += NGW) { const int b = row >> 13, s = row & (S - 1);
+    const int b = (gw * 2) / NGW, wsub = gw - b * (NGW / 2), nsub = NGW / 2;
+    for (int s = wsub; s < S; s += nsub) { const int row = b * S + s;
         int sl[16];
 #pragma unroll
         for (int e = 0; e < 16; ++e) sl[e] = __builtin_amdgcn_readfirstlane(slotmap[((size_t)(b * NE + e)) * S + s]);
@@ -512,12 +551,21 @@
         for (int e = 0; e < 16; ++e) { if (sl[e] >= 0) { const GAS v4u* yp = (const GAS v4u*)(Y + ((size_t)(b * NE + e) * CAP + sl[e]) * D) + F.lane; const v4u a = yp[0], c = yp[64];
                 acc[0] += bf_lo(a.x); acc[1] += bf_hi(a.x); acc[2] += bf_lo(a.y); acc[3] += bf_hi(a.y); acc[4] += bf_lo(a.z); acc[5] += bf_hi(a.z); acc[6] += bf_lo(a.w); acc[7] += bf_hi(a.w);
                 acc[8] += bf_lo(c.x); acc[9] += bf_hi(c.x); acc[10] += bf_lo(c.y); acc[11] += bf_hi(c.y); acc[12] += bf_lo(c.z); acc[13] += bf_hi(c.z); acc[14] += bf_lo(c.w); acc[15] += bf_hi(c.w); } }
+        float ss = 0.f;
 #pragma unroll
         for (int j = 0; j < 2; ++j) { const int c0 = 512 * j + 8 * F.lane; GAS f32x4* xp = (GAS f32x4*)(x + (size_t)row * D + c0); const f32x4* gp = (const f32x4*)(mod + b * 6 * D + 5 * D + c0);
             const f32x4 g0 = gp[0], g1 = gp[1]; f32x4 x0 = xp[0], x1 = xp[1];
             x0.x += g0.x * acc[8 * j + 0]; x0.y += g0.y * acc[8 * j + 1]; x0.z += g0.z * acc[8 * j + 2]; x0.w += g0.w * acc[8 * j + 3];
             x1.x += g1.x * acc[8 * j + 4]; x1.y += g1.y * acc[8 * j + 5]; x1.z += g1.z * acc[8 * j + 6]; x1.w += g1.w * acc[8 * j + 7];
-            xp[0] = x0; xp[1] = x1; }
+            xp[0] = x0; xp[1] = x1;
+            acc[8 * j + 0] = x0.x; acc[8 * j + 1] = x0.y; acc[8 * j + 2] = x0.z; acc[8 * j + 3] = x0.w; acc[8 * j + 4] = x1.x; acc[8 * j + 5] = x1.y; acc[8 * j + 6] = x1.z; acc[8 * j + 7] = x1.w;
+            ss += (x0.x * x0.x + x0.y * x0.y) + (x0.z * x0.z + x0.w * x0.w) + (x1.x * x1.x + x1.y * x1.y) + (x1.z * x1.z + x1.w * x1.w); }
+        if (nxt) { const float rstd = rsqrtf(wave_sum(ss, F.lane) * (1.0f / D) + EPS);
+#pragma unroll
+            for (int j = 0; j < 2; ++j) { const int c0 = 512 * j + 8 * F.lane; v4u o; float hv[8];
+#pragma unroll
+                for (int i = 0; i < 8; ++i) hv[i] = acc[8 * j + i] * rstd * gainn[c0 + i] * (1.0f + modn[b * 6 * D + 1 * D + c0 + i]) + modn[b * 6 * D + c0 + i];
+                o.x = pk2(hv[0], hv[1]); o.y = pk2(hv[2], hv[3]); o.z = pk2(hv[4], hv[5]); o.w = pk2(hv[6], hv[7]); *(GAS v4u*)(H + (size_t)row * D + c0) = o; } }
     }
 }
 
@@ -545,7 +593,7 @@
     return off_b(32 * ks + 8 * g + 4 * t + q, 2 * c + (pp >> 1)) + 8 * (pp & 1);
 }
 
-__device__ __forceinline__ void phase_aa(const Params& p, Frame& F, int l) {
+__device__ __forceinline__ void phase_aa(const Params& p, Frame& F, int l, const float* x) {
     const float* mod = (const float*)(p.ws + WS_MOD) + (size_t)l * NB * 6 * D; const float* gain = (const float*)(p.ws + WS_PAR) + PAR_NMIX + l * D;
     const int gw = F.vcu * NWAVES + F.wave, NGW = F.G * NWAVES;
     const int b = (gw * 2) / NGW, wsub = gw - b * (NGW / 2), nsub = NGW / 2;
@@ -553,7 +601,7 @@
 #pragma unroll
     for (int j = 0; j < 4; ++j) { const int c = 256 * j + 4 * F.lane; const f32x4 g = *(const f32x4*)(gain + c), sc = *(const f32x4*)(mod + b * 6 * D + 1 * D + c);
         Av[j] = g * (sc + 1.0f); Bv[j] = *(const f32x4*)(mod + b * 6 * D + 0 * D + c); }
-    const float* x = p.out; bf16* H = (bf16*)(p.ws + WS_H);
+    bf16* H = (bf16*)(p.ws + WS_H);
     for (int s = wsub; s < S; s += nsub) {
         const int row = b * S + s;
         asm volatile("" ::: "memory");
@@ -674,45 +722,66 @@
     }
 }
 
-__device__ __forceinline__ void phase_fa(const Params& p, Frame& F, int l) {
-    const float* mod = (const float*)(p.ws + WS_MOD) + (size_t)l * NB * 6 * D; const float* gain = (const float*)(p.ws + WS_PAR) + PAR_NMIX + l * D;
-    const float* x = p.out; bf16* TA = (bf16*)(p.ws + WS_TA);
-    const float* __restrict__ R64T = (const float*)(p.ws + WS_TAB + 65536);
-    LAS unsigned short* hb = (LAS unsigned short*)F.lds;
+__device__ __forceinline__ void phase_fa(const Params& p, Frame& F, int l, const float* xraw) {
+    const bf16* H = (const bf16*)(p.ws + WS_H); bf16* TA = (bf16*)(p.ws + WS_TA);
+    const bf16* R64B = (const bf16*)(p.ws + WS_TAB + 65536);
+    const int lane = F.lane, g4 = lane >> 4, ql = lane & 15;
     for (int U = F.vcu; U < NB * 128; U += F.G) {
         const int b = U >> 7, s2 = U & 127;
         __syncthreads();
-        { f32x4 Av[4], Bv[4];
-#pragma unroll
-          for (int j = 0; j < 4; ++j) { const int c = 256 * j + 4 * F.lane; const f32x4 g = *(const f32x4*)(gain + c), sc = *(const f32x4*)(mod + b * 6 * D + 1 * D + c);
-              Av[j] = g * (sc + 1.0f); Bv[j] = *(const f32x4*)(mod + b * 6 * D + 0 * D + c); }
-          for (int r8 = 0; r8 < 8; ++r8) { const int s1 = F.wave * 8 + r8; const int row = b * S + 128 * s1 + s2;
-              f32x4 h[4]; float ss = 0.f;
-#pragma unroll
-              for (int j = 0; j < 4; ++j) { h[j] = *(const GAS f32x4*)(x + (size_t)row * D + 256 * j + 4 * F.lane); ss += (h[j].x * h[j].x + h[j].y * h[j].y) + (h[j].z * h[j].z + h[j].w * h[j].w); }
-              const float rstd = rsqrtf(wave_sum(ss, F.lane) * (1.0f / D) + EPS);
-#pragma unroll
-              for (int j = 0; j < 4; ++j) { h[j] = h[j] * rstd * Av[j] + Bv[j];
-                  v2u o; o.x = pk2(h[j].x, h[j].y); o.y = pk2(h[j].z, h[j].w); *(LAS v2u*)(hb + s1 * 1024 + 256 * j + 4 * F.lane) = o; } } }
+        if (xraw) {
+            const float* mod = (const float*)(p.ws + WS_MOD) + (size_t)l * NB * 6 * D; const float* gain = (const float*)(p.ws + WS_PAR) + PAR_NMIX + l * D;
+            f32x4 Av[4], Bv[4];
+#pragma unroll
+            for (int j = 0; j < 4; ++j) { const int c = 256 * j + 4 * lane; const f32x4 g = *(const f32x4*)(gain + c), sc = *(const f32x4*)(mod + b * 6 * D + 1 * D + c);
+                Av[j] = g * (sc + 1.0f); Bv[j] = *(const f32x4*)(mod + b * 6 * D + 0 * D + c); }
+#pragma unroll 1
+            for (int r4 = 0; r4 < 2; ++r4) { f32x4 h[4][4];
+#pragma unroll
+                for (int r = 0; r < 4; ++r)
+#pragma unroll
+                    for (int j = 0; j < 4; ++j) h[r][j] = *(const GAS f32x4*)(xraw + ((size_t)b * S + 128 * (F.wave * 8 + r4 * 4 + r) + s2) * D + 256 * j + 4 * lane);
+#pragma unroll
+                for (int r = 0; r < 4; ++r) { const int s1 = F.wave * 8 + r4 * 4 + r; float ss = 0.f;
+#pragma unroll
+                    for (int j = 0; j < 4; ++j) ss += (h[r][j].x * h[r][j].x + h[r][j].y * h[r][j].y) + (h[r][j].z * h[r][j].z + h[r][j].w * h[r][j].w);
+                    const float rstd = rsqrtf(wave_sum(ss, lane) * (1.0f / D) + EPS);
+#pragma unroll
+                    for (int j = 0; j < 4; ++j) { const f32x4 hv = h[r][j] * rstd * Av[j] + Bv[j]; const int c = 256 * j + 4 * lane;
+                        v2u o; o.x = pk2(hv.x, hv.y); o.y = pk2(hv.z, hv.w); *(LAS v2u*)(F.lds + (c >> 7) * 16384 + off_b(s1, (c & 127) >> 3) + (c & 7) * 2) = o; } } }
+        } else {
+#pragma unroll 4
+            for (int i = 0; i < 16; ++i) { const int q = F.tid + 512 * i, row = q >> 7, c128 = q & 127;
+                const v4u v = *(const GAS v4u*)(H + ((size_t)b * S + 128 * row + s2) * D + c128 * 8);
+                *(LAS v4u*)(F.lds + (c128 >> 4) * 16384 + off_b(row, c128 & 15)) = v; }
+        }
+        bf16x8 rf[4][2];
+#pragma unroll
+        for (int rb = 0; rb < 4; ++rb)
+#pragma unroll
+            for (int ks = 0; ks < 2; ++ks) rf[rb][ks] = *(const GAS bf16x8*)(R64B + (16 * rb + ql) * 64 + 32 * ks + 8 * g4);
         __syncthreads();
-        for (int pass = 0; pass < 2; ++pass) {
-            const int col = F.tid + 512 * pass;
-            float ev[32], ov[32];
-            ev[0] = __builtin_bit_cast(float, (unsigned)hb[col] << 16); ov[0] = __builtin_bit_cast(float, (unsigned)hb[32 * 1024 + col] << 16);
-#pragma unroll
-            for (int s = 1; s < 32; ++s) { const float a = __builtin_bit_cast(float, (unsigned)hb[s * 1024 + col] << 16), c2 = __builtin_bit_cast(float, (unsigned)hb[(64 - s) * 1024 + col] << 16); ev[s] = a + c2; ov[s] = a - c2; }
-            bf16* tb = TA + (size_t)b * 32 * 2 * 128 * 1024 + (size_t)s2 * 1024 + col;
+        const unsigned ibase = lds_addr(F.lds) + F.wave * 16384;
 #pragma unroll 1
-            for (int r = 0; r <= 32; ++r) { const float* __restrict__ cr = R64T + r * 32; float a = ev[0] + ((r & 1) ? -ov[0] : ov[0]);
-#pragma unroll
-                for (int s = 1; s < 32; ++s) a += ev[s] * cr[s];
-                const int uh = (r == 0) ? 0 : (r == 32 ? 1 : 2 * r);
-                tb[(size_t)uh * 128 * 1024] = (bf16)f2bf(a); }
-#pragma unroll 1
-            for (int r = 33; r < 64; ++r) { const float* __restrict__ cr = R64T + r * 32; float a = 0.f;
-#pragma unroll
-                for (int s = 1; s < 32; ++s) a += ov[s] * cr[s];
-                tb[(size_t)(2 * (r - 32) + 1) * 128 * 1024] = (bf16)f2bf(a); }
+        for (int c4 = 0; c4 < 2; ++c4) {
+            f32x4 acc[4][4];
+#pragma unroll
+            for (int cb = 0; cb < 4; ++cb)
+#pragma unroll
+                for (int rb = 0; rb < 4; ++rb) acc[cb][rb] = (f32x4){0.f, 0.f, 0.f, 0.f};
+#pragma unroll
+            for (int ks = 0; ks < 2; ++ks) { bf16x8 f0, f1, f2, f3; unsigned a[8];
+#pragma unroll
+                for (int i = 0; i < 4; ++i) { a[2 * i] = ibase + tr_read_addr_16(lane, 4 * c4 + i, ks, 0); a[2 * i + 1] = ibase + tr_read_addr_16(lane, 4 * c4 + i, ks, 1); }
+                tr_frag4(a[0], a[1], a[2], a[3], a[4], a[5], a[6], a[7], f0, f1, f2, f3);
+#pragma unroll
+                for (int rb = 0; rb < 4; ++rb) { acc[0][rb] = MFMA16(f0, rf[rb][ks], acc[0][rb]); acc[1][rb] = MFMA16(f1, rf[rb][ks], acc[1][rb]);
+                    acc[2][rb] = MFMA16(f2, rf[rb][ks], acc[2][rb]); acc[3][rb] = MFMA16(f3, rf[rb][ks], acc[3][rb]); } }
+#pragma unroll
+            for (int rb = 0; rb < 4; ++rb) { const int r = 16 * rb + ql; const int uh = (r == 0) ? 0 : (r == 32 ? 1 : (r < 32 ? 2 * r : 2 * (r - 32) + 1));
+                bf16* tp = TA + (((size_t)b * 64 + uh) * 128 + s2) * 1024 + 128 * F.wave + 64 * c4 + 4 * g4;
+#pragma unroll
+                for (int cb = 0; cb < 4; ++cb) { const f32x4 v = acc[cb][rb]; v2u w; w.x = pk2(v.x, v.y); w.y = pk2(v.z, v.w); *(GAS v2u*)(tp + 16 * cb) = w; } }
         }
     }
 }
@@ -759,23 +828,6 @@
     }
 }
 
-__device__ __forceinline__ void phase_fd(const Params& p, Frame& F, int l) {
-    const float* mod = (const float*)(p.ws + WS_MOD) + (size_t)l * NB * 6 * D; const float* PQ = (const float*)(p.ws + WS_PQ); const float* y4096 = (const float*)(p.ws + WS_MISC);
-    float* x = p.out;
-    const int gw = F.vcu * NWAVES + F.wave, NGW = F.G * NWAVES;
-    for (int row = gw; row < T; row += NGW) { const int b = row >> 13, k = row & (S - 1), m = k & 63, q = k >> 6;
-        int r; float sg = 1.0f; bool special = false;
-        if (m >= 1 && m <= 31) { r = m * 128 + q; }
-        else if (m >= 33) { const int kp = S - k; r = (kp & 63) * 128 + (kp >> 6); sg = -1.0f; }
-        else if (m == 0) { if (q <= 63) r = q; else if (q == 64) { r = 0; special = true; } else { r = 128 - q; sg = -1.0f; } }
-        else { if (q <= 63) r = 64 + q; else { r = 64 + (127 - q); sg = -1.0f; } }
-        const float* P = PQ + ((size_t)(b * 4096 + r)) * 2048;
-#pragma unroll
-        for (int j = 0; j < 4; ++j) { const int c = 256 * j + 4 * F.lane; f32x4 y;
-            if (special) y = *(const f32x4*)(y4096 + b * 1024 + c); else y = *(const GAS f32x4*)(P + c) + *(const GAS f32x4*)(P + 1024 + c) * sg;
-            GAS f32x4* xp = (GAS f32x4*)(x + (size_t)row * D + c); const f32x4 g = *(const f32x4*)(mod + b * 6 * D + 2 * D + c); *xp = *xp + g * y; }
-    }
-}
 __device__ __forceinline__ void fc_extra(const Params& p, Frame& F, int l) {
     const float* Yr = (const float*)(p.ws + WS_MISC + 8192); float* y4096 = (float*)(p.ws + WS_MISC); const bf16* W = (const bf16*)(p.ws + WS_WFF) + (size_t)(l >> 1) * 2048 * 1024;
     const int gw = F.vcu * NWAVES + F.wave, NGW = F.G * NWAVES;
@@ -789,23 +841,34 @@
 __device__ __forceinline__ void pro_small(const Params& p, Frame& F) {
     const int gt = F.vcu * NTHR + F.tid, NGT = F.G * NTHR;
     float* mod = (float*)(p.ws + WS_MOD);
-    if (gt < DEPTH * 6 * D) { const int l = gt / (6 * D), j = gt - l * 6 * D; const float* w = p.in[IN_WADA] + (size_t)l * D * 6 * D + j; const float* c = p.in[IN_C];
-        float a0 = 0.f, a1 = 0.f;
-#pragma unroll 8
-        for (int i = 0; i < D; ++i) { const float wv = w[(size_t)i * 6 * D]; const float c0 = c[i], c1 = c[D + i]; a0 += c0 / (1.f + expf(-c0)) * wv; a1 += c1 / (1.f + expf(-c1)) * wv; }
-        const float bb = p.in[IN_BADA][l * 6 * D + j];
-        mod[((size_t)l * NB + 0) * 6 * D + j] = a0 + bb; mod[((size_t)l * NB + 1) * 6 * D + j] = a1 + bb; }
+    { LAS float* sc = (LAS float*)F.lds; LAS float* part = sc + 2 * D;
+      for (int i = F.tid; i < 2 * D; i += NTHR) { const float cv = p.in[IN_C][i]; sc[i] = cv / (1.f + expf(-cv)); }
+      __syncthreads();
+      for (int cb = F.vcu; cb < DEPTH * 6 * D / 96; cb += F.G) {
+          const int col0 = cb * 96, l = col0 / (6 * D), j0 = col0 - l * 6 * D;
+          if (F.tid < 480) { const int cc = F.tid % 96, ks = F.tid / 96; const int k0 = ks * 205, k1 = (k0 + 205 < D) ? k0 + 205 : D;
+              const float* w = p.in[IN_WADA] + (size_t)l * D * 6 * D + j0 + cc; float a0 = 0.f, a1 = 0.f;
+#pragma unroll 16
+              for (int i = k0; i < k1; ++i) { const float wv = w[(size_t)i * 6 * D]; a0 += sc[i] * wv; a1 += sc[D + i] * wv; }
+              part[(ks * 2 + 0) * 96 + cc] = a0; part[(ks * 2 + 1) * 96 + cc] = a1; }
+          __syncthreads();
+          if (F.tid < 192) { const int bb = F.tid / 96, cc = F.tid % 96; float a = p.in[IN_BADA][l * 6 * D + j0 + cc];
+#pragma unroll
+              for (int ks = 0; ks < 5; ++ks) a += part[(ks * 2 + bb) * 96 + cc];
+              mod[((size_t)l * NB + bb) * 6 * D + j0 + cc] = a; }
+          __syncthreads(); } }
     { float* par = (float*)(p.ws + WS_PAR);
       for (int i = gt; i < 4096; i += NGT) { par[PAR_NMIX + i] = p.in[IN_NMIX][i]; par[PAR_NFFN + i] = p.in[IN_NFFN][i]; }
       for (int i = gt; i < 128; i += NGT) { par[PAR_QG + i] = p.in[IN_QG][i]; par[PAR_KG + i] = p.in[IN_KG][i]; }
       for (int i = gt; i < 32; i += NGT) par[PAR_SINK + i] = p.in[IN_SINK][i];
       for (int i = gt; i < DEPTH * D * NE; i += NGT) par[PAR_WR + i] = p.in[IN_WR][i]; }
-    float* biasrel = (float*)(p.ws + WS_TAB); float* R64T = (float*)(p.ws + WS_TAB + 65536); bf16* MBT = (bf16*)(p.ws + WS_MBT); bf16* CS = (bf16*)(p.ws + WS_CS);
+    float* biasrel = (float*)(p.ws + WS_TAB); bf16* MBT = (bf16*)(p.ws + WS_MBT); bf16* CS = (bf16*)(p.ws + WS_CS);
     for (int i = gt; i < NH * 257; i += NGT) { const int h = i / 257, r = i - h * 257, rel = r - 128, n = rel < 0 ? -rel : rel;
         int bk = (n < 8) ? n : 8 + (n >= 12) + (n >= 16) + (n >= 23) + (n >= 32) + (n >= 46) + (n >= 64) + (n >= 91);
         bk += (rel > 0) ? 16 : 0; biasrel[i] = p.in[IN_RELB][bk * NH + h] * 1.44269504f; }
-    for (int i = gt; i < 64 * 32; i += NGT) { const int r = i >> 5, s = i & 31; float sv, cv;
-        if (r <= 32) { sincospif((float)((r * s) & 63) / 32.0f, &sv, &cv); R64T[i] = cv; } else { sincospif((float)(((r - 32) * s) & 63) / 32.0f, &sv, &cv); R64T[i] = -sv; } }
+    { bf16* R64B = (bf16*)(p.ws + WS_TAB + 65536);
+      for (int i = gt; i < 64 * 64; i += NGT) { const int r = i >> 6, s = i & 63; float sv, cv;
+          if (r <= 32) { sincospif((float)((r * s) & 63) / 32.0f, &sv, &cv); R64B[i] = (bf16)f2bf(cv); } else { sincospif((float)(((r - 32) * s) & 63) / 32.0f, &sv, &cv); R64B[i] = (bf16)f2bf(-sv); } } }
     for (int i = gt; i < 512 * 256; i += NGT) { const int rr = i >> 8, m = i & 255, cs = rr >> 8, nn = rr & 255; float sv, cv; sincospif((float)((nn * m) & 255) / 128.0f, &sv, &cv); CS[i] = (bf16)f2bf(cs ? sv : cv); }
     for (int i = gt; i < 32 * 256 * 256; i += NGT) { const int u = i >> 16, o = (i >> 8) & 255, K = i & 255, ri = o >> 7, j = o & 127, half = K >> 7, s2 = K & 127; float val = 0.f;
         if (u >= 1) { const int k = u + 64 * j; float sv, cv; sincospif((float)((s2 * k) & 8191) / 4096.0f, &sv, &cv);
@@ -813,19 +876,19 @@
         else { const int blk = j >> 6, k = (blk ? 32 : 0) + 64 * (j & 63); if (half == blk) { float sv, cv; sincospif((float)((s2 * k) & 8191) / 4096.0f, &sv, &cv); val = (ri == 0) ? cv : -sv; } }
         MBT[i] = (bf16)f2bf(val); }
 }
+__device__ __forceinline__ CvtItem dense_item(const Params& p, int it) {
+    constexpr int I_QKV = 16 * 24, I_SQ = 16 * 16; CvtItem ci; int r = it;
+    if (r < 2 * I_QKV) { const int j = r / I_QKV; r -= j * I_QKV; const int kt = r / 24, ntile = r % 24;
+        ci.src = p.in[IN_WQKV] + (size_t)j * D * QKVN + (size_t)kt * 64 * QKVN + ntile * 64; ci.N = QKVN; ci.dst = (bf16*)(p.ws + WS_WQKV) + ((size_t)j * QKVN + ntile * 64) * D + kt * 64; ci.ldk = D; return ci; }
+    r -= 2 * I_QKV; const int which = r / (2 * I_SQ); r -= which * 2 * I_SQ; const int j = r / I_SQ; r -= j * I_SQ; const int kt = r >> 4, ntile = r & 15;
+    ci.src = (which ? p.in[IN_WFO] : p.in[IN_WAO]) + (size_t)j * D * D + (size_t)kt * 64 * D + ntile * 64; ci.N = D;
+    ci.dst = (bf16*)(p.ws + (which ? WS_WFO : WS_WAO)) + ((size_t)j * D + ntile * 64) * D + kt * 64; ci.ldk = D; return ci;
+}
 __device__ __forceinline__ void pro_cvt_dense(const Params& p, Frame& F) {
     LAS float* scr = (LAS float*)(F.lds + F.wave * 16640);
     const int gw = F.vcu * NWAVES + F.wave, NGW = F.G * NWAVES;
-    constexpr int I_QKV = 16 * 24, I_SQ = 16 * 16, NIT = 2 * I_QKV + 4 * I_SQ;
-    for (int it = gw; it < NIT; it += NGW) {
-        int r = it;
-        if (r < 2 * I_QKV) { const int j = r / I_QKV; r -= j * I_QKV; const int kt = r / 24, ntile = r % 24;
-            cvt_tile64(p.in[IN_WQKV] + (size_t)j * D * QKVN + (size_t)kt * 64 * QKVN + ntile * 64, QKVN, (bf16*)(p.ws + WS_WQKV) + ((size_t)j * QKVN + ntile * 64) * D + kt * 64, D, scr, F.lane, 1.0f); continue; }
-        r -= 2 * I_QKV; const int which = r / (2 * I_SQ); r -= which * 2 * I_SQ; const int j = r / I_SQ; r -= j * I_SQ; const int kt = r >> 4, ntile = r & 15;
-        const float* src = (which ? p.in[IN_WFO] : p.in[IN_WAO]) + (size_t)j * D * D + (size_t)kt * 64 * D + ntile * 64;
-        bf16* dst = (bf16*)(p.ws + (which ? WS_WFO : WS_WAO)) + ((size_t)j * D + ntile * 64) * D + kt * 64;
-        cvt_tile64(src, D, dst, D, scr, F.lane, 1.0f);
-    }
+    constexpr int NIT = 2 * 16 * 24 + 4 * 16 * 16;
+    for (int it = gw; it < NIT; it += NGW) { f32x4 v[16]; const CvtItem ci = dense_item(p, it); cvt_load(ci, v, F.lane); cvt_store(ci, v, scr, F.lane); }
 }
 
 namespace pg8 {
@@ -837,7 +900,11 @@
         u.pm = tm + 4 * cs; u.pn = g; u.A = A + (size_t)tm * (256 * 1024 * 2) + g * 512; u.B = B + (size_t)cs * (256 * 256 * 2); return true; } };
 }
 
-constexpr int NPHASE = 1 + 10 * DEPTH;
+constexpr int NPH_L = 9, NPHASE = 1 + NPH_L * DEPTH;
+#ifndef PROBE_MASK
+#define PROBE_MASK 0
+#endif
+#define DUP(bit) _Pragma("unroll 1") for (int rep_ = 0; rep_ < (((PROBE_MASK) >> (bit)) & 1) + 1; ++rep_)
 __global__ void __launch_bounds__(NTHR, 2) mk_fwd(Params p) {
     extern __shared__ __attribute__((aligned(16))) unsigned char lds_raw[];
     Frame F; F.lds = (LAS unsigned char*)lds_raw;
@@ -853,35 +920,37 @@
 #define RELAUNDER() do { int t_ = threadIdx.x; asm volatile("" : "+v"(t_)); F.tid = t_; F.lane = t_ & 63; } while (0)
 #define PHASE_CTX() Params q; do { unsigned long long w_ = (unsigned long long)p.ws, o_ = (unsigned long long)p.out; asm volatile("" : "+s"(w_), "+s"(o_)); q.ws = (unsigned char*)w_; q.out = (float*)o_; RELAUNDER(); } while (0)
 
-    if (IN(0)) {
+    if (IN(0)) DUP(0) {
         RELAUNDER(); pro_small(p, F);
+        __syncthreads();
         RELAUNDER(); pro_cvt_dense(p, F);
         const int gw = F.vcu * NWAVES + F.wave, NGW = F.G * NWAVES;
-        for (int l = 0; l < DEPTH; ++l) { RELAUNDER(); cvt_moe_layer(p, F, l, gw, NGW); }
+        RELAUNDER(); cvt_moe_layer(p, F, 0, gw, NGW, 3 * 8192);
+        if (F.vcu == 0 && F.tid == 0) { unsigned long long* pt = (unsigned long long*)(p.ws + WS_PAR + 512 * 1024); pt[0] = (unsigned long long)p.in[IN_WG]; pt[1] = (unsigned long long)p.in[IN_WU]; pt[2] = (unsigned long long)p.in[IN_WD]; pt[3] = (unsigned long long)p.in[IN_X]; }
         __syncthreads();
     }
     SEAM(0);
     for (int l = 0; l < DEPTH; ++l) {
-        const int base = 1 + 10 * l; const bool fourier = (l & 1) == 0; const int jl = l >> 1;
-                if (IN(base + 0)) {
+        const int base = 1 + NPH_L * l; const bool fourier = (l & 1) == 0; const int jl = l >> 1;
+        if (IN(base + 0)) DUP(1) {
             PHASE_CTX();
             if (fourier) {
-                phase_fa(q, F, l);
+                const float* xin0 = nullptr; if (l == 0) xin0 = (const float*)((const unsigned long long*)(q.ws + WS_PAR + 512 * 1024))[3];
+                phase_fa(q, F, l, xin0);
                 __syncthreads();
                 pg8::SchedFold Sc{(const char*)(q.ws + WS_WFO + (size_t)jl * D * D * 2), (const char*)(q.ws + WS_CS), F.G, F.vcu};
                 pg8::EpiBf16 E{(bf16*)(q.ws + WS_WFF + (size_t)jl * 2048 * 1024 * 2), 1024, nullptr, 1.0f / 1448.15468787f, 0};
                 pg8::gemm_phase<pg8::EpiBf16, pg8::SchedFold, 256, 1024, 256>(F.lds, Sc, E);
-            } else phase_aa(q, F, l);
-        }
-        SEAM(base + 0);
-        if (IN(base + 1)) {
-            PHASE_CTX();
-            if (fourier) phase_fb(q, F);
-            else {
+            } else {
                 pg8::SchedPlain Sc{(const char*)(q.ws + WS_H), (const char*)(q.ws + WS_WQKV + (size_t)jl * QKVN * D * 2), (size_t)256 * 1024 * 2, (size_t)256 * 1024 * 2, 64, 6, F.G, (int)blockIdx.x, 8, 0};
                 pg8::EpiBf16 E{(bf16*)(q.ws + WS_QKV), QKVN, nullptr, 1.0f, 0};
                 pg8::gemm_phase<pg8::EpiBf16, pg8::SchedPlain, 1024, 1024, 1024>(F.lds, Sc, E);
             }
+        }
+        SEAM(base + 0);
+        if (IN(base + 1)) DUP(2) {
+            PHASE_CTX();
+            if (fourier) phase_fb(q, F); else phase_ac(q, F, l);
         }
         SEAM(base + 1);
         if (IN(base + 2)) {
@@ -891,41 +960,44 @@
                 pg8::EpiF32 E{(float*)(q.ws + WS_PQ), 2048};
                 pg8::gemm_phase<pg8::EpiF32, pg8::SchedFC, 1024, 2048, 1024>(F.lds, Sc, E);
                 RELAUNDER(); fc_extra(q, F, l);
-            } else phase_ac(q, F, l);
-        }
-        SEAM(base + 2);
-        if (IN(base + 3)) {
-            PHASE_CTX();
-            if (fourier) phase_fd(q, F, l);
-            else {
+            } else {
                 pg8::SchedPlain Sc{(const char*)(q.ws + WS_O), (const char*)(q.ws + WS_WAO + (size_t)jl * D * D * 2), (size_t)256 * 1024 * 2, (size_t)256 * 1024 * 2, 64, 4, F.G, (int)blockIdx.x, 8, 0};
                 pg8::EpiResid E{q.out, (const float*)(q.ws + WS_MOD) + (size_t)l * NB * 6 * D + 2 * D};
                 pg8::gemm_phase<pg8::EpiResid, pg8::SchedPlain, 1024, 1024, 1024>(F.lds, Sc, E);
             }
         }
+        SEAM(base + 2);
+        if (IN(base + 3)) { PHASE_CTX(); const float* xin = q.out; if (l == 0) xin = (const float*)((const unsigned long long*)(q.ws + WS_PAR + 512 * 1024))[3]; phase_ma(q, F, l, fourier, xin); }
         SEAM(base + 3);
-        if (IN(base + 4)) { PHASE_CTX(); phase_ma(q, F, l); }
+        if (IN(base + 4)) { PHASE_CTX(); phase_mb(q, F); }
         SEAM(base + 4);
-        if (IN(base + 5)) { PHASE_CTX(); phase_mb(q, F); }
+        if (IN(base + 5)) DUP(6) { PHASE_CTX(); phase_mc(q, F); }
         SEAM(base + 5);
-        if (IN(base + 6)) { PHASE_CTX(); phase_mc(q, F); }
+        if (IN(base + 6)) DUP(7) {
+            PHASE_CTX();
+            const int nper = (2048 + F.G - 1) / F.G, rsplit = (l + 1 < DEPTH) ? (F.vcu & 7) * nper / 8 + 1 : nper;
+#pragma unroll 1
+            for (int part = 0; part < 2; ++part) {
+                pg8::SchedMoE Sc{(const char*)(q.ws + WS_XIN), (const char*)(q.ws + WS_W1 + (size_t)l * NE * 4096 * 1024 * 2), (size_t)256 * 1024 * 2, (size_t)256 * 1024 * 2, 16, F.G, (int)blockIdx.x, part ? rsplit : 0, part ? nper - rsplit : rsplit, 0};
+                pg8::EpiSwiGLU E{(bf16*)(q.ws + WS_ACT), 2048};
+                pg8::gemm_phase<pg8::EpiSwiGLU, pg8::SchedMoE, 1024, 1024, 1024>(F.lds, Sc, E);
+                if (part == 0 && l + 1 < DEPTH) { RELAUNDER();
+                    const unsigned long long* pt = (const unsigned long long*)(q.ws + WS_PAR + 512 * 1024);
+                    q.in[IN_WG] = (const float*)pt[0]; q.in[IN_WU] = (const float*)pt[1]; q.in[IN_WD] = (const float*)pt[2];
+                    const int slot = F.vcu & 7, nslotw = (F.G >> 3) * NWAVES, per = 3 * 8192 / 8;
+                    cvt_moe_layer(q, F, l + 1, slot * per + (F.vcu >> 3) * NWAVES + F.wave, nslotw, (slot + 1) * per); __syncthreads(); }
+            }
+        }
         SEAM(base + 6);
-        if (IN(base + 7)) {
+        if (IN(base + 7)) DUP(8) {
             PHASE_CTX();
-            pg8::SchedMoE Sc{(const char*)(q.ws + WS_XIN), (const char*)(q.ws + WS_W1 + (size_t)l * NE * 4096 * 1024 * 2), (size_t)256 * 1024 * 2, (size_t)256 * 1024 * 2, 16, F.G, (int)blockIdx.x, 0};
-            pg8::EpiSwiGLU E{(bf16*)(q.ws + WS_ACT), 2048};
-            pg8::gemm_phase<pg8::EpiSwiGLU, pg8::SchedMoE, 1024, 1024, 1024>(F.lds, Sc, E);
-        }
-        SEAM(base + 7);
-        if (IN(base + 8)) {
-            PHASE_CTX();
-            pg8::SchedMoE Sc{(const char*)(q.ws + WS_ACT), (const char*)(q.ws + WS_W2 + (size_t)l * NE * 1024 * 2048 * 2), (size_t)256 * 2048 * 2, (size_t)256 * 2048 * 2, 4, F.G, (int)blockIdx.x, 0};
+            pg8::SchedMoE Sc{(const char*)(q.ws + WS_ACT), (const char*)(q.ws + WS_W2 + (size_t)l * NE * 1024 * 2048 * 2), (size_t)256 * 2048 * 2, (size_t)256 * 2048 * 2, 4, F.G, (int)blockIdx.x, 0, 1 << 20, 0};
             pg8::EpiBf16 E{(bf16*)(q.ws + WS_Y), 1024, (const float*)(q.ws + WS_GATE), 1.0f, 0};
             pg8::gemm_phase<pg8::EpiBf16, pg8::SchedMoE, 2048, 2048, 2048>(F.lds, Sc, E);
         }
+        SEAM(base + 7);
+        if (IN(base + 8)) { PHASE_CTX(); phase_mf(q, F, l); }
         SEAM(base + 8);
-        if (IN(base + 9)) { PHASE_CTX(); phase_mf(q, F, l); }
-        SEAM(base + 9);
     }
 #undef IN
 #undef SEAM
@@ -945,7 +1017,6 @@
     }
     if (grid < 0) return;
     Params P{}; for (int i = 0; i < 17; ++i) P.in[i] = (const float*)d_in[i]; P.out = (float*)d_out; P.ws = (unsigned char*)d_ws;
-    (void)hipMemcpyAsync(d_out, d_in[0], (size_t)T * D * 4, hipMemcpyDeviceToDevice, stream);
 #if MK_MODE == 0
     (void)hipMemsetAsync((char*)d_ws + WS_CTL, 0, CTL_ZERO_BYTES, stream);
     P.ph_lo = 0; P.ph_hi = NPHASE; hipLaunchKernelGGL(mk_fwd, dim3(grid), dim3(NTHR), LDS_BYTES, stream, P);
```

Result: faster. 3.109 ms (-12.3%).
